# Optimization experiments

Hardware: AMD Instinct MI355X
Metric: run time of the kernel (lower is better)

## Reference

```python
"""Hybrid streaming-encoder trunk: Hymba-style parallel head groups (forgetting attention + differential attention).

Each layer is a single pre-normalised mixer sub-layer. One combined input projection produces, for the
forgetting-attention (FoX) group: q, k, v, a SiLU gate path and per-head forget-gate logits; and for the
differential-attention group: paired q/k, double-width v and a SiLU gate path. The gated outputs of both
groups are concatenated and sent through one output projection, followed by a plain residual add.
A final RMSNorm closes the trunk.

Inputs:  x (BATCH, SEQ, D_MODEL) float32 plus the per-layer parameters listed in setup_inputs().
Output:  (BATCH, SEQ, D_MODEL).
"""
import math
import jax, jax.numpy as jnp
from jax import lax

D_MODEL = 1024
BATCH = 1
SEQ = 16384
DEPTH = 1

CHUNK = 64
Q_BLOCK = 128
HEAD_DIM = 64
N_HEADS_FOX = 8
WIDTH_FOX = N_HEADS_FOX * HEAD_DIM
N_HEADS_DIFF = 4
DIFF_V_DIM = 2 * HEAD_DIM
WIDTH_DIFF = N_HEADS_DIFF * DIFF_V_DIM
WIDTH_DIFF_QK = 2 * N_HEADS_DIFF * HEAD_DIM
MIX_WIDTH = WIDTH_FOX + WIDTH_DIFF
COL_SIZES = (WIDTH_FOX, WIDTH_FOX, WIDTH_FOX, WIDTH_FOX, N_HEADS_FOX,
             WIDTH_DIFF_QK, WIDTH_DIFF_QK, WIDTH_DIFF, WIDTH_DIFF)
IN_COLS = 4 * WIDTH_FOX + N_HEADS_FOX + 2 * WIDTH_DIFF_QK + 2 * WIDTH_DIFF
ROPE_THETA = 10000.0
EPS = 1e-6
FORGET_BIAS_OFFSET = 3.0


def rms_norm(x, g):
    xf = x.astype(jnp.float32)
    y = xf * lax.rsqrt(jnp.mean(xf * xf, axis=-1, keepdims=True) + EPS)
    return (y * g.astype(jnp.float32)).astype(x.dtype)


def split_columns(h):
    outs, start = [], 0
    for size in COL_SIZES:
        outs.append(h[..., start:start + size])
        start += size
    return outs


def to_heads(t, n_heads):
    b, s, w = t.shape
    return t.reshape(b, s, n_heads, w // n_heads).transpose(0, 2, 1, 3)


def from_heads(t):
    b, h, s, d = t.shape
    return t.transpose(0, 2, 1, 3).reshape(b, s, h * d)


def rope(x, pos):
    d = x.shape[-1]
    inv_freq = ROPE_THETA ** (-jnp.arange(0, d, 2, dtype=jnp.float32) / d)
    ang = pos.astype(jnp.float32)[:, None] * inv_freq[None, :]
    cos, sin = jnp.cos(ang), jnp.sin(ang)
    xf = x.astype(jnp.float32)
    x1, x2 = xf[..., : d // 2], xf[..., d // 2:]
    out = jnp.concatenate([x1 * cos - x2 * sin, x2 * cos + x1 * sin], axis=-1)
    return out.astype(x.dtype)


def blocks_to_seq(o):
    nb, b, h, qb, d = o.shape
    return o.transpose(1, 2, 0, 3, 4).reshape(b, h, nb * qb, d)


def forgetting_attention(q, k, v, log_f):
    """FoX: softmax(q k^T / sqrt(d) + F[t] - F[s]) v with F = cumsum(log f), per-frame causal.
    q, k, v: (B, H, S, d); log_f: (B, H, S) float32."""
    seq = q.shape[2]
    scale = HEAD_DIM ** -0.5
    cum_f = jnp.cumsum(log_f, axis=-1)
    kpos = jnp.arange(seq)

    def one_block(i):
        start = i * Q_BLOCK
        qb = lax.dynamic_slice_in_dim(q, start, Q_BLOCK, axis=2)
        fq = lax.dynamic_slice_in_dim(cum_f, start, Q_BLOCK, axis=2)
        s = jnp.einsum('bhqd,bhkd->bhqk', qb, k, preferred_element_type=jnp.float32) * scale
        s = s + (fq[..., :, None] - cum_f[..., None, :])
        qpos = start + jnp.arange(Q_BLOCK)
        mask = kpos[None, :] <= qpos[:, None]
        s = jnp.where(mask, s, -jnp.inf)
        p = jax.nn.softmax(s, axis=-1)
        return jnp.einsum('bhqk,bhkd->bhqd', p.astype(v.dtype), v)

    out = lax.map(one_block, jnp.arange(seq // Q_BLOCK))
    return blocks_to_seq(out)


def differential_attention(q, k, v, lam, subln_g, lambda_init):
    """Diff-Transformer: (softmax(q1 k1^T) - lam * softmax(q2 k2^T)) v, chunk-causal mask,
    per-head RMSNorm and (1 - lambda_init) scaling.
    q, k: (B, 2H, S, d) with maps (2h, 2h+1) forming head h; v: (B, H, S, 2d)."""
    b, h2, seq, _ = q.shape
    scale = HEAD_DIM ** -0.5
    kchunk = jnp.arange(seq) // CHUNK

    def one_block(i):
        start = i * Q_BLOCK
        qb = lax.dynamic_slice_in_dim(q, start, Q_BLOCK, axis=2)
        s = jnp.einsum('bhqd,bhkd->bhqk', qb, k, preferred_element_type=jnp.float32) * scale
        qchunk = (start + jnp.arange(Q_BLOCK)) // CHUNK
        mask = kchunk[None, :] <= qchunk[:, None]
        s = jnp.where(mask, s, -jnp.inf)
        p = jax.nn.softmax(s, axis=-1).reshape(b, h2 // 2, 2, Q_BLOCK, seq)
        a = p[:, :, 0] - lam * p[:, :, 1]
        return jnp.einsum('bhqk,bhkd->bhqd', a.astype(v.dtype), v)

    out = blocks_to_seq(lax.map(one_block, jnp.arange(seq // Q_BLOCK)))
    out = rms_norm(out, subln_g)
    return (out.astype(jnp.float32) * (1.0 - lambda_init)).astype(v.dtype)


def setup_inputs(seed: int = 0) -> dict:
    key = jax.random.key(seed)
    ks = jax.random.split(key, 12)
    x = jax.random.normal(ks[0], (BATCH, SEQ, D_MODEL), jnp.float32)
    norm_g = 1.0 + 0.02 * jax.random.normal(ks[1], (DEPTH, D_MODEL), jnp.float32)
    w_in = jax.random.normal(ks[2], (DEPTH, D_MODEL, IN_COLS), jnp.float32) * D_MODEL ** -0.5
    b_forget = FORGET_BIAS_OFFSET + 0.5 * jax.random.normal(ks[3], (DEPTH, N_HEADS_FOX), jnp.float32)
    lambda_q1 = 0.1 * jax.random.normal(ks[4], (DEPTH, HEAD_DIM), jnp.float32)
    lambda_k1 = 0.1 * jax.random.normal(ks[5], (DEPTH, HEAD_DIM), jnp.float32)
    lambda_q2 = 0.1 * jax.random.normal(ks[6], (DEPTH, HEAD_DIM), jnp.float32)
    lambda_k2 = 0.1 * jax.random.normal(ks[7], (DEPTH, HEAD_DIM), jnp.float32)
    subln_g = 1.0 + 0.02 * jax.random.normal(ks[8], (DEPTH, DIFF_V_DIM), jnp.float32)
    w_out = jax.random.normal(ks[9], (DEPTH, MIX_WIDTH, D_MODEL), jnp.float32) * MIX_WIDTH ** -0.5
    final_g = 1.0 + 0.02 * jax.random.normal(ks[10], (D_MODEL,), jnp.float32)
    return {"x": x, "norm_g": norm_g, "w_in": w_in, "b_forget": b_forget,
            "lambda_q1": lambda_q1, "lambda_k1": lambda_k1,
            "lambda_q2": lambda_q2, "lambda_k2": lambda_k2,
            "subln_g": subln_g, "w_out": w_out, "final_g": final_g}


def reference(x, norm_g, w_in, b_forget, lambda_q1, lambda_k1, lambda_q2, lambda_k2,
              subln_g, w_out, final_g):
    seq = x.shape[1]
    pos = jnp.arange(seq, dtype=jnp.int32)
    h = x
    for layer in range(DEPTH):
        lambda_init = 0.8 - 0.6 * math.exp(-0.3 * layer)
        u = rms_norm(h, norm_g[layer])
        proj = jnp.einsum('bsd,dc->bsc', u, w_in[layer])
        (fq, fk, fv, fg, fz, dq, dk, dv, dg) = split_columns(proj)

        z = fz.astype(jnp.float32) + b_forget[layer].astype(jnp.float32)
        log_f = jax.nn.log_sigmoid(z).transpose(0, 2, 1)
        y_fox = forgetting_attention(to_heads(fq, N_HEADS_FOX), to_heads(fk, N_HEADS_FOX),
                                     to_heads(fv, N_HEADS_FOX), log_f)
        y_fox = from_heads(y_fox) * jax.nn.silu(fg)

        lam = (jnp.exp(jnp.sum(lambda_q1[layer].astype(jnp.float32) * lambda_k1[layer].astype(jnp.float32)))
               - jnp.exp(jnp.sum(lambda_q2[layer].astype(jnp.float32) * lambda_k2[layer].astype(jnp.float32)))
               + lambda_init)
        qd = rope(to_heads(dq, 2 * N_HEADS_DIFF), pos)
        kd = rope(to_heads(dk, 2 * N_HEADS_DIFF), pos)
        vd = to_heads(dv, N_HEADS_DIFF)
        y_diff = differential_attention(qd, kd, vd, lam, subln_g[layer], lambda_init)
        y_diff = from_heads(y_diff) * jax.nn.silu(dg)

        mixed = jnp.concatenate([y_fox, y_diff], axis=-1)
        h = h + jnp.einsum('bsc,cd->bsd', mixed, w_out[layer])
    return rms_norm(h, final_g)
```

## Files before the change

kernel.hip:

```cpp
#include <hip/hip_runtime.h>
#include <hip/hip_cooperative_groups.h>
#include <cstdio>
#include <cstdint>
namespace cg = cooperative_groups;
#ifndef MK_N_LAUNCHES
#define MK_N_LAUNCHES 1
#endif
constexpr int SEQ = 16384, DM = 1024, NCOL_IN = 4104, NPROJ = 4096;
constexpr float LOG2E = 1.4426950408889634f;
constexpr float C2F = 0.125f * 1.4426950408889634f;
constexpr float EPS = 1e-6f;
namespace pg8 {
#define PG8_LAS __attribute__((address_space(3)))
typedef unsigned short bf16_t;
typedef short bf16x8 __attribute__((ext_vector_type(8)));
typedef float f32x4 __attribute__((ext_vector_type(4)));
typedef unsigned u32x4 __attribute__((ext_vector_type(4)));
constexpr int BM = 256, BK = 64, HALF = 128, HTB = HALF * BK * 2  , STAGE_BYTES = 8 * HTB, NXCD = 8, WGM = 8;

__host__ __device__ __forceinline__ int lds_byte(int r, int c) { const int st = (r >> 4) * 2 + (c >> 5), rr = r & 15, cc = c & 31, ob = rr * 64 + cc * 2; return st * 1024 + (ob ^ (((ob >> 9) & 1) << 5)); }
__host__ __device__ __forceinline__ void stage_rc(int b, int& R, int& C) { const int st = b / 1024, sb = b % 1024, swz = sb ^ (((sb >> 9) & 1) << 5); R = (st >> 1) * 16 + swz / 64; C = (st & 1) * 32 + (swz % 64) / 2; }
__host__ __device__ __forceinline__ int perm32(int rho) { const int n = rho >> 4, i = rho & 15; return 8 * (i >> 2) + 4 * n + (i & 3); }

struct Unit { int pm, pn; };
struct Gemm { const bf16_t* A; const bf16_t* Bt; int M, N, K; };

struct StaticOrder {
    int nM, nN, nwg, G, c;
    __host__ __device__ void init(int M, int N, int G_, int c_) { nM = M / BM; nN = N / BM; nwg = nM * nN; G = G_; c = c_; }
    __host__ __device__ bool next(int i, Unit& u) const {
        const long L = (long)i * G + c; if (L >= nwg) return false;
        int wgid = (int)L; { const int q = nwg / NXCD, r = nwg % NXCD, xcd = wgid % NXCD, off = wgid / NXCD; wgid = (xcd < r ? xcd * (q + 1) : r * (q + 1) + (xcd - r) * q) + off; }
        const int nig = WGM * nN, gid = wgid / nig, fm = gid * WGM, gsz = (nM - fm) < WGM ? (nM - fm) : WGM;
        u.pm = fm + ((wgid % nig) % gsz); u.pn = (wgid % nig) / gsz; return true;
    }
    __device__ __forceinline__ void a_ready(const Unit&) const {}
    __device__ __forceinline__ void done(const Unit&) const {}
};


typedef float f32x2 __attribute__((ext_vector_type(2)));
typedef __bf16 bf16x2_t __attribute__((ext_vector_type(2)));
__device__ __forceinline__ unsigned cvt_pk_bf16(float lo, float hi) { f32x2 v = {lo, hi}; bf16x2_t b = __builtin_convertvector(v, bf16x2_t); return __builtin_bit_cast(unsigned, b); }
__device__ __forceinline__ float silu_f(float v) { return v * __builtin_amdgcn_rcpf(1.0f + __builtin_amdgcn_exp2f(-LOG2E * v)); }

struct EpiProj {
    static constexpr bool PERM = true, AFTER_DRAIN = false;
    bf16_t* P; const float* rope; unsigned* kmax;
    template <int MODE  >
    __device__ __forceinline__ void run(const f32x4 (&acc)[2][2][4][2], const Unit& u, int wr, int wc, int fr, int fq) const {
        const int row0 = u.pm * BM + wr * 64 + fr, within = 32 * (wc & 1) + 8 * fq, slot0 = 4 * u.pn + (wc >> 1);
#pragma unroll
        for (int ai = 0; ai < 2; ++ai)
#pragma unroll
            for (int m = 0; m < 4; ++m) {
                const int row = row0 + ai * HALF + m * 16;
                f32x4 c01 = {1.f, 0.f, 1.f, 0.f}, c23 = {1.f, 0.f, 1.f, 0.f};
                if (MODE >= 3) { const f32x4* rp = (const f32x4*)(rope + ((size_t)row * 32 + 16 * (wc & 1) + 4 * fq) * 2); c01 = rp[0]; c23 = rp[1]; }
#pragma unroll
                for (int bj = 0; bj < 2; ++bj) {
                    f32x4 v0 = acc[ai][bj][m][0], v1 = acc[ai][bj][m][1];
                    if (MODE >= 3) {
                        f32x4 r0, r1;
                        r0[0] = v0[0] * c01[0] - v0[1] * c01[1]; r0[1] = v0[1] * c01[0] + v0[0] * c01[1];
                        r0[2] = v0[2] * c01[2] - v0[3] * c01[3]; r0[3] = v0[3] * c01[2] + v0[2] * c01[3];
                        r1[0] = v1[0] * c23[0] - v1[1] * c23[1]; r1[1] = v1[1] * c23[0] + v1[0] * c23[1];
                        r1[2] = v1[2] * c23[2] - v1[3] * c23[3]; r1[3] = v1[3] * c23[2] + v1[2] * c23[3];
                        v0 = r0; v1 = r1;
                    }
                    if (MODE == 1 || MODE == 4) { v0 = v0 * C2F; v1 = v1 * C2F; }
                    if (MODE == 2) { v0[0] = silu_f(v0[0]); v0[1] = silu_f(v0[1]); v0[2] = silu_f(v0[2]); v0[3] = silu_f(v0[3]);
                                     v1[0] = silu_f(v1[0]); v1[1] = silu_f(v1[1]); v1[2] = silu_f(v1[2]); v1[3] = silu_f(v1[3]); }
                    u32x4 w; w.x = cvt_pk_bf16(v0[0], v0[1]); w.y = cvt_pk_bf16(v0[2], v0[3]); w.z = cvt_pk_bf16(v1[0], v1[1]); w.w = cvt_pk_bf16(v1[2], v1[3]);
                    *(u32x4*)(P + ((size_t)(slot0 + 2 * bj) * SEQ + row) * 64 + within) = w;
                }
            }
    }
    __device__ __forceinline__ void operator()(const f32x4 (&acc)[2][2][4][2], const Unit& u, int wr, int wc, int fr, int fq) const {
        const int g = u.pn >> 1;
        if (g == 0) run<1>(acc, u, wr, wc, fr, fq);
        else if (g == 3 || g == 7) run<2>(acc, u, wr, wc, fr, fq);
        else if (g == 4) run<4>(acc, u, wr, wc, fr, fq);
        else if (g == 5) run<3>(acc, u, wr, wc, fr, fq);
        else run<0>(acc, u, wr, wc, fr, fq);
        if (g == 1) {
            const int lane = fr + 16 * fq;
#pragma unroll
            for (int bj = 0; bj < 2; ++bj) { float mx = 0.f;
#pragma unroll
                for (int ai = 0; ai < 2; ++ai)
#pragma unroll
                    for (int m = 0; m < 4; ++m) { const f32x4 v0 = acc[ai][bj][m][0], v1 = acc[ai][bj][m][1];
                        float ss = (v0[0] * v0[0] + v0[1] * v0[1]) + (v0[2] * v0[2] + v0[3] * v0[3]) + (v1[0] * v1[0] + v1[1] * v1[1]) + (v1[2] * v1[2] + v1[3] * v1[3]);
                        ss += __shfl_xor(ss, 16); ss += __shfl_xor(ss, 32); mx = __builtin_fmaxf(mx, ss); }
                mx = __builtin_fmaxf(mx, __shfl_xor(mx, 1)); mx = __builtin_fmaxf(mx, __shfl_xor(mx, 2)); mx = __builtin_fmaxf(mx, __shfl_xor(mx, 4)); mx = __builtin_fmaxf(mx, __shfl_xor(mx, 8));
                if (lane == 0) atomicMax(kmax + (((u.pn - 2) * 4 + 2 * bj + (wc >> 1)) * 2 + (wc & 1)), __float_as_uint(mx)); }
        }
    }
};

struct EpiOut {
    static constexpr bool PERM = false, AFTER_DRAIN = false;
    const float* x; float* out; float* rowss;
    __device__ __forceinline__ void operator()(const f32x4 (&acc)[2][2][4][2], const Unit& u, int wr, int wc, int fr, int fq) const {
        const int col0 = u.pn * BM + wc * 32 + 4 * fq;
#pragma unroll
        for (int ai = 0; ai < 2; ++ai)
#pragma unroll
            for (int m = 0; m < 4; ++m) {
                const int row = u.pm * BM + ai * HALF + wr * 64 + m * 16 + fr; const size_t off = (size_t)row * DM + col0; float ss = 0.f;
#pragma unroll
                for (int bj = 0; bj < 2; ++bj)
#pragma unroll
                    for (int n = 0; n < 2; ++n) { const f32x4 xv = *(const f32x4*)(x + off + bj * HALF + n * 16); const f32x4 h = xv + acc[ai][bj][m][n];
                        *(f32x4*)(out + off + bj * HALF + n * 16) = h; ss += (h[0] * h[0] + h[1] * h[1]) + (h[2] * h[2] + h[3] * h[3]); }
                ss += __shfl_xor(ss, 16); ss += __shfl_xor(ss, 32);
                if (fq == 0) unsafeAtomicAdd(rowss + row, ss);
            }
    }
};

template <class Epi, class Sched, bool ALIGN_EPI = false, bool SP2 = false>
__device__ __forceinline__ void gemm_phase(PG8_LAS unsigned char* lds, const Gemm g, const Sched& S, const Epi& E) {
    const int tid = threadIdx.x, wid = __builtin_amdgcn_readfirstlane(tid >> 6), lane = tid & 63, wr = wid >> 2, wc = wid & 3, fr = lane & 15, fq = lane >> 4;
    const int K = g.K, nt = K / BK;
    unsigned voffA[2], voffB[2];
#pragma unroll
    for (int i = 0; i < 2; ++i) { int R, C; stage_rc(tid * 16 + i * 8192, R, C); const int Rb = Epi::PERM ? ((R & ~31) + perm32(R & 31)) : R;
        voffA[i] = (unsigned)(R * K + C) * 2u; voffB[i] = (unsigned)(Rb * K + C) * 2u; }
    const size_t kstep = (size_t)(BK * 2);
    const size_t hstep = (size_t)HALF * K * 2;
    const size_t tstep = 2 * hstep;
    const unsigned ldsw = (unsigned)wid * 1024u;
    const int aoff = lds_byte(wr * 64 + fr, fq * 8), boff = lds_byte(wc * 32 + fr, fq * 8);
#define PG8_SA(b, h) (((b) * 2 + (h)) * HTB)
#define PG8_SB(b, h) ((4 + (b) * 2 + (h)) * HTB)
#define PG8_STAGE(bufoff, gbase, voff) do { _Pragma("unroll") for (int _i = 0; _i < 2; ++_i) \
        __builtin_amdgcn_global_load_lds((const unsigned*)((const char*)(gbase) + (voff)[_i]), (PG8_LAS unsigned*)(lds + (bufoff) + ldsw + _i * 8192), 16, 0, 0); } while (0)
#define PG8_LDA(dst, b, h) do { _Pragma("unroll") for (int m = 0; m < 4; ++m) _Pragma("unroll") for (int k = 0; k < 2; ++k) dst[m][k] = *(const PG8_LAS bf16x8*)(lds + PG8_SA(b, h) + aoff + m * 2048 + k * 1024); } while (0)
#define PG8_LDB(dst, b, h) do { _Pragma("unroll") for (int n = 0; n < 2; ++n) _Pragma("unroll") for (int k = 0; k < 2; ++k) dst[n][k] = *(const PG8_LAS bf16x8*)(lds + PG8_SB(b, h) + boff + n * 2048 + k * 1024); } while (0)
#define PG8_MMA(ai, bj, At, Bt) do { __builtin_amdgcn_s_setprio(1); _Pragma("unroll") for (int m = 0; m < 4; ++m) _Pragma("unroll") for (int n = 0; n < 2; ++n) _Pragma("unroll") for (int k = 0; k < 2; ++k) \
        acc[ai][bj][m][n] = __builtin_amdgcn_mfma_f32_16x16x32_bf16(Bt[n][k], At[m][k], acc[ai][bj][m][n], 0, 0, 0); __builtin_amdgcn_s_setprio(0); } while (0)
#define PG8_WAIT_V(n) asm volatile("s_waitcnt vmcnt(" #n ")" ::: "memory")
#define PG8_WAIT_L(n) asm volatile("s_waitcnt lgkmcnt(" #n ")" ::: "memory")
#define PG8_BAR __builtin_amdgcn_s_barrier()
#define PG8_SCHED __builtin_amdgcn_sched_barrier(0)
    Unit cur, nxt; int ui = 0;
    if (!S.next(0, cur)) return;
    f32x4 acc[2][2][4][2];
#pragma unroll
    for (int a = 0; a < 2; ++a)
#pragma unroll
        for (int b = 0; b < 2; ++b)
#pragma unroll
            for (int m = 0; m < 4; ++m)
#pragma unroll
                for (int n = 0; n < 2; ++n) acc[a][b][m][n] = (f32x4){0.f, 0.f, 0.f, 0.f};
    bf16x8 At[4][2], B0[2][2], B1[2][2];
    const char* cA = (const char*)g.A + (size_t)cur.pm * tstep; const char* cB = (const char*)g.Bt + (size_t)cur.pn * tstep;
    S.a_ready(cur);
    if constexpr (SP2) {
        PG8_STAGE(PG8_SB(0, 0), cB, voffB); PG8_STAGE(PG8_SB(0, 1), cB + hstep, voffB); PG8_STAGE(PG8_SA(0, 0), cA, voffA); PG8_STAGE(PG8_SA(0, 1), cA + hstep, voffA);
        if (wr == 1) PG8_BAR;
        PG8_WAIT_V(2); PG8_BAR;
        PG8_STAGE(PG8_SB(1, 0), cB + kstep, voffB); PG8_STAGE(PG8_SA(1, 0), cA + kstep, voffA); PG8_STAGE(PG8_SB(1, 1), cB + hstep + kstep, voffB);
        PG8_WAIT_V(6); PG8_BAR;
    } else {
        PG8_STAGE(PG8_SB(0, 0), cB, voffB); PG8_STAGE(PG8_SA(0, 0), cA, voffA); PG8_STAGE(PG8_SB(0, 1), cB + hstep, voffB); PG8_STAGE(PG8_SA(0, 1), cA + hstep, voffA);
        if (wr == 1) PG8_BAR;
        PG8_WAIT_V(4); PG8_BAR;
        PG8_STAGE(PG8_SB(1, 0), cB + kstep, voffB); PG8_STAGE(PG8_SA(1, 0), cA + kstep, voffA); PG8_STAGE(PG8_SB(1, 1), cB + hstep + kstep, voffB);
        PG8_WAIT_V(6); PG8_BAR;
    }
    for (;;) {
        const bool has_next = S.next(ui + 1, nxt);
        const char* nA = has_next ? (const char*)g.A + (size_t)nxt.pm * tstep : cA; const char* nB = has_next ? (const char*)g.Bt + (size_t)nxt.pn * tstep : cB;
        for (int t = 0; t < nt; t += 2) {
            const bool last = (t == nt - 2);
            const char* a1 = cA + (size_t)(t + 1) * kstep;
            const char* a2 = last ? nA : cA + (size_t)(t + 2) * kstep; const char* b2 = last ? nB : cB + (size_t)(t + 2) * kstep;
            const char* a3 = a2 + kstep; const char* b3 = b2 + kstep;
            if (last && has_next) S.a_ready(nxt);
            if constexpr (SP2) {
            PG8_LDB(B0, 0, 0); PG8_LDB(B1, 0, 1); PG8_SCHED; PG8_LDA(At, 0, 0); PG8_STAGE(PG8_SA(1, 1), a1 + hstep, voffA);
            PG8_WAIT_V(8); PG8_WAIT_L(0); PG8_BAR; PG8_MMA(0, 0, At, B0); PG8_MMA(0, 1, At, B1); PG8_BAR; PG8_SCHED;
            PG8_LDA(At, 0, 1); PG8_STAGE(PG8_SB(0, 0), b2, voffB); PG8_STAGE(PG8_SB(0, 1), b2 + hstep, voffB); PG8_STAGE(PG8_SA(0, 0), a2, voffA);
            PG8_WAIT_V(8); PG8_WAIT_L(0); PG8_BAR; PG8_MMA(1, 0, At, B0); PG8_MMA(1, 1, At, B1); PG8_BAR; PG8_SCHED;
            PG8_LDB(B0, 1, 0); PG8_LDB(B1, 1, 1); PG8_SCHED; PG8_LDA(At, 1, 0); PG8_STAGE(PG8_SA(0, 1), a2 + hstep, voffA);
            PG8_WAIT_V(8); PG8_WAIT_L(0); PG8_BAR; PG8_MMA(0, 0, At, B0); PG8_MMA(0, 1, At, B1); PG8_BAR; PG8_SCHED;
            PG8_LDA(At, 1, 1); PG8_STAGE(PG8_SB(1, 0), b3, voffB); PG8_STAGE(PG8_SB(1, 1), b3 + hstep, voffB); PG8_STAGE(PG8_SA(1, 0), a3, voffA);
            PG8_WAIT_V(8); PG8_WAIT_L(0); PG8_BAR; PG8_MMA(1, 0, At, B0); PG8_MMA(1, 1, At, B1); PG8_BAR; PG8_SCHED;
            } else {
            PG8_LDB(B0, 0, 0); PG8_SCHED; PG8_LDA(At, 0, 0); PG8_STAGE(PG8_SA(1, 1), a1 + hstep, voffA);
            PG8_WAIT_L(8); PG8_BAR; PG8_WAIT_L(0); PG8_MMA(0, 0, At, B0); PG8_BAR; PG8_SCHED;
            PG8_LDB(B1, 0, 1); PG8_STAGE(PG8_SB(0, 0), b2, voffB);
            PG8_BAR; PG8_WAIT_L(0); PG8_MMA(0, 1, At, B1); PG8_BAR;
            PG8_LDA(At, 0, 1); PG8_STAGE(PG8_SA(0, 0), a2, voffA);
            PG8_BAR; PG8_WAIT_L(0); PG8_MMA(1, 0, At, B0); PG8_BAR; PG8_SCHED;
            PG8_STAGE(PG8_SB(0, 1), b2 + hstep, voffB);
            PG8_WAIT_V(6); PG8_BAR; PG8_MMA(1, 1, At, B1); PG8_BAR;
            PG8_LDB(B0, 1, 0); PG8_SCHED; PG8_LDA(At, 1, 0); PG8_STAGE(PG8_SA(0, 1), a2 + hstep, voffA);
            PG8_WAIT_L(8); PG8_BAR; PG8_WAIT_L(0); PG8_MMA(0, 0, At, B0); PG8_BAR; PG8_SCHED;
            PG8_LDB(B1, 1, 1); PG8_STAGE(PG8_SB(1, 0), b3, voffB);
            PG8_BAR; PG8_WAIT_L(0); PG8_MMA(0, 1, At, B1); PG8_BAR;
            PG8_LDA(At, 1, 1); PG8_STAGE(PG8_SA(1, 0), a3, voffA);
            PG8_BAR; PG8_WAIT_L(0); PG8_MMA(1, 0, At, B0); PG8_BAR; PG8_SCHED;
            PG8_STAGE(PG8_SB(1, 1), b3 + hstep, voffB);
            PG8_WAIT_V(6); PG8_BAR; PG8_MMA(1, 1, At, B1); PG8_BAR;
            }
        }
        if constexpr (ALIGN_EPI) { if (wr == 0) PG8_BAR; }
        if constexpr (!Epi::AFTER_DRAIN) { E(acc, cur, wr, wc, fr, fq); S.done(cur); }
        if (!has_next) break;
#pragma unroll
        for (int a = 0; a < 2; ++a)
#pragma unroll
            for (int b = 0; b < 2; ++b)
#pragma unroll
                for (int m = 0; m < 4; ++m)
#pragma unroll
                    for (int n = 0; n < 2; ++n) acc[a][b][m][n] = (f32x4){0.f, 0.f, 0.f, 0.f};
        cur = nxt; cA = nA; cB = nB; ++ui;
        if constexpr (ALIGN_EPI) { if (wr == 1) PG8_BAR; }
    }
    PG8_WAIT_V(0);
    if constexpr (!ALIGN_EPI) { if (wr == 0) PG8_BAR; }
    PG8_BAR;
    if constexpr (Epi::AFTER_DRAIN) { E.fused(acc, cur, wr, wc, fr, fq, lds, wid, lane); S.done(cur); }
#undef PG8_SA
#undef PG8_SB
#undef PG8_STAGE
#undef PG8_LDA
#undef PG8_LDB
#undef PG8_MMA
#undef PG8_WAIT_V
#undef PG8_WAIT_L
#undef PG8_BAR
#undef PG8_SCHED
}
}

namespace att {
#define LAS __attribute__((address_space(3)))
typedef unsigned short bf16_t;
typedef short bf16x8 __attribute__((ext_vector_type(8)));
typedef short s16x4 __attribute__((ext_vector_type(4)));
typedef short v4i16_t __attribute__((ext_vector_type(4)));
typedef float f32x16 __attribute__((ext_vector_type(16)));
typedef float f32x4 __attribute__((ext_vector_type(4)));
typedef float f32x2 __attribute__((ext_vector_type(2)));
typedef unsigned u32x4 __attribute__((ext_vector_type(4)));
typedef __bf16 bf16x2_t __attribute__((ext_vector_type(2)));
constexpr int K_OFF = 0, V_OFF = 16384, G_OFF = 49152, FLAG_OFF = 49664, WSF_OFF = 50176, OST_OFF = 53248, ATT_BYTES = OST_OFF + 8 * 8192;
constexpr float THR = 8.0f;
__device__ __forceinline__ int crow(int r, int hi) { return (r & 3) + 8 * (r >> 2) + 4 * hi; }
__device__ __forceinline__ unsigned cvtpk(float lo, float hi) { f32x2 v = {lo, hi}; bf16x2_t b = __builtin_convertvector(v, bf16x2_t); return __builtin_bit_cast(unsigned, b); }
__device__ __forceinline__ void glds16(const void* g, unsigned lds_dst) { unsigned keep;
    asm volatile("s_mov_b32 %0, m0\n\ts_mov_b32 m0, %2\n\ts_nop 0\n\tglobal_load_lds_dwordx4 %1, off\n\ts_mov_b32 m0, %0" : "=&s"(keep) : "v"(g), "s"(lds_dst) : "memory"); }
__device__ __forceinline__ void glds4(const void* g, unsigned lds_dst) { unsigned keep;
    asm volatile("s_mov_b32 %0, m0\n\ts_mov_b32 m0, %2\n\ts_nop 0\n\tglobal_load_lds_dword %1, off\n\ts_mov_b32 m0, %0" : "=&s"(keep) : "v"(g), "s"(lds_dst) : "memory"); }
#define ATT_WAIT_BAR0() asm volatile("s_waitcnt vmcnt(0) lgkmcnt(0)\n\ts_barrier" ::: "memory")
#define ATT_MFMA(a, b, c) __builtin_amdgcn_mfma_f32_32x32x16_bf16(a, b, c, 0, 0, 0)
__device__ __forceinline__ s16x4 vtr(LAS const unsigned char* p) { return __builtin_bit_cast(s16x4, __builtin_amdgcn_ds_read_tr16_b64_v4i16((LAS v4i16_t*)p)); }
__device__ __forceinline__ float rowmax32(const f32x16& p0, const f32x16& p1) {
    float a = __builtin_fmaxf(p0[0], p1[0]);
#pragma unroll
    for (int r = 1; r < 16; ++r) a = __builtin_fmaxf(__builtin_fmaxf(a, p0[r]), p1[r]);
    auto rr = __builtin_amdgcn_permlane32_swap(__float_as_uint(a), __float_as_uint(a), false, false);
    return __builtin_fmaxf(__uint_as_float(rr[0]), __uint_as_float(rr[1]));
}
__device__ __forceinline__ float halfsum(float v) {
    auto rr = __builtin_amdgcn_permlane32_swap(__float_as_uint(v), __float_as_uint(v), false, false);
    return __uint_as_float(rr[0]) + __uint_as_float(rr[1]);
}

template <int DV, bool FOX>
__device__ __forceinline__ void attn_pass(LAS unsigned char* lds, const bf16_t* __restrict__ Qh, const bf16_t* __restrict__ Kh, const bf16_t* __restrict__ Va, const bf16_t* __restrict__ Vb,
                                          const float* __restrict__ Gh, const unsigned* __restrict__ kmx, int qb, f32x16 (&o)[DV / 32], float& l_out) {
    const int tid = threadIdx.x, lane = tid & 63, r32 = lane & 31, hi = lane >> 5;
    const int w = __builtin_amdgcn_readfirstlane(tid >> 6);
    const int q0 = qb * 256, NTu = 4 * qb + 4, my_nt = 4 * qb + (w >> 1) + 1;
    const unsigned lds0 = (unsigned)(uintptr_t)lds;
    LAS float* wsf = (LAS float*)(lds + WSF_OFF) + w * 64;
    const bf16_t* ksrc = Kh + (size_t)lane * 64 + w * 8;
    const size_t voff = (size_t)(16 * (w & 3) + (lane >> 2)) * 64 + (w >> 2) * 32 + (lane & 3) * 8;
    const bf16_t* vsrcA = Va + voff; const bf16_t* vsrcB = (DV == 128) ? Vb + voff : Va;
    const unsigned kdst = lds0 + K_OFF + w * 1024, vdstA = lds0 + V_OFF + w * 1024, vdstB = lds0 + V_OFF + (w + 8) * 1024, gdst = lds0 + G_OFF;
#define ATT_DMA(t, sl) do { const size_t to_ = (size_t)(t) * 4096; \
        glds16(ksrc + to_, (unsigned)__builtin_amdgcn_readfirstlane(kdst + (sl) * 8192)); \
        glds16(vsrcA + to_, (unsigned)__builtin_amdgcn_readfirstlane(vdstA + (sl) * 16384)); \
        if (DV == 128) glds16(vsrcB + to_, (unsigned)__builtin_amdgcn_readfirstlane(vdstB + (sl) * 16384)); \
        if (FOX) { if (w == 0) glds4(Gh + (size_t)(t) * 64 + lane, (unsigned)__builtin_amdgcn_readfirstlane(gdst + (sl) * 256)); } } while (0)
    ATT_DMA(FOX ? NTu - 1 : 0, 0);
    bf16x8 qr[4];
    { const bf16_t* Qw = Qh + (size_t)(q0 + 32 * w + r32) * 64 + hi * 8;
#pragma unroll
      for (int d0 = 0; d0 < 4; ++d0) qr[d0] = *(const bf16x8*)(Qw + d0 * 16); }
    const float gq = FOX ? Gh[q0 + 32 * w + r32] : 0.f;
    float bq = 0.f;
    if (FOX) { float n1 = 0.f, n2 = 0.f;
#pragma unroll
        for (int e = 0; e < 8; ++e) { const float a0 = __uint_as_float((unsigned)(unsigned short)qr[0][e] << 16), a1 = __uint_as_float((unsigned)(unsigned short)qr[1][e] << 16),
                                                  a2 = __uint_as_float((unsigned)(unsigned short)qr[2][e] << 16), a3 = __uint_as_float((unsigned)(unsigned short)qr[3][e] << 16);
            n1 += a0 * a0 + a1 * a1; n2 += a2 * a2 + a3 * a3; }
        n1 = halfsum(n1); n2 = halfsum(n2);
        const unsigned k1 = __hip_atomic_load(kmx, __ATOMIC_RELAXED, __HIP_MEMORY_SCOPE_AGENT), k2 = __hip_atomic_load(kmx + 1, __ATOMIC_RELAXED, __HIP_MEMORY_SCOPE_AGENT);
        bq = 1.01f * (sqrtf(n1) * sqrtf(__uint_as_float(k1)) + sqrtf(n2) * sqrtf(__uint_as_float(k2))); }
    float cref = gq;
    f32x16 cinit;
#pragma unroll
    for (int r = 0; r < 16; ++r) cinit[r] = gq;
    float l = 0.f;
#pragma unroll
    for (int d = 0; d < DV / 32; ++d)
#pragma unroll
        for (int r = 0; r < 16; ++r) o[d][r] = 0.f;
    bool first = true;
    for (int i = 0; i < NTu; ++i) {
        ATT_WAIT_BAR0();
        const int t = FOX ? NTu - 1 - i : i, sl = i & 1;
        if (FOX && i > 0) {
            const u32x4 fa = *(LAS const u32x4*)(lds + FLAG_OFF + (sl ^ 1) * 32), fb = *(LAS const u32x4*)(lds + FLAG_OFF + (sl ^ 1) * 32 + 16);
            const unsigned all_ = (fa.x & fa.y) & (fa.z & fa.w) & (fb.x & fb.y) & (fb.z & fb.w);
            if (__builtin_amdgcn_readfirstlane(all_) != 0u) break;
        }
        unsigned done_w = 0u;
        if (i + 1 < NTu) ATT_DMA(FOX ? t - 1 : t + 1, sl ^ 1);
        if (t < my_nt) {
            LAS const unsigned char* kp = lds + K_OFF + sl * 8192 + hi * 1024 + r32 * 16;
            f32x16 p0, p1;
#pragma unroll
            for (int d0 = 0; d0 < 4; ++d0) {
                const bf16x8 b0 = *(LAS const bf16x8*)(kp + d0 * 2048), b1 = *(LAS const bf16x8*)(kp + d0 * 2048 + 512);
                if (d0 == 0) { p0 = ATT_MFMA(b0, qr[0], cinit); p1 = ATT_MFMA(b1, qr[0], cinit); }
                else { p0 = ATT_MFMA(b0, qr[d0], p0); p1 = ATT_MFMA(b1, qr[d0], p1); }
            }
            if (FOX) {
                LAS const float* gp = (LAS const float*)(lds + G_OFF + sl * 256) + 4 * hi;
#pragma unroll
                for (int g = 0; g < 4; ++g) { const f32x4 a = *(LAS const f32x4*)(gp + 8 * g), b = *(LAS const f32x4*)(gp + 32 + 8 * g);
#pragma unroll
                    for (int e = 0; e < 4; ++e) { p0[4 * g + e] -= a[e]; p1[4 * g + e] -= b[e]; } }
                if (t == my_nt - 1) {
                    const int lim = 32 * (w & 1) + r32;
#pragma unroll
                    for (int r = 0; r < 16; ++r) { const int kk = crow(r, hi); if (kk > lim) p0[r] = -INFINITY; if (kk + 32 > lim) p1[r] = -INFINITY; }
                }
            }
            const float rm = rowmax32(p0, p1);
            if (first || __any(rm > THR)) {
                const float dl = first ? rm : __builtin_fmaxf(rm, 0.f);
                p0 = p0 - dl; p1 = p1 - dl; cinit = cinit - dl; cref -= dl;
                if (!first) {
                    const float f = __builtin_amdgcn_exp2f(-dl); l *= f;
                    if (hi == 0) wsf[r32] = f;
                    __builtin_amdgcn_fence(__ATOMIC_RELEASE, "wavefront");
#pragma unroll
                    for (int r = 0; r < 16; ++r) { const float fr_ = wsf[crow(r, hi)];
#pragma unroll
                        for (int d = 0; d < DV / 32; ++d) o[d][r] *= fr_; }
                }
                first = false;
            }
            float sacc = 0.f;
#pragma unroll
            for (int r = 0; r < 16; ++r) { p0[r] = __builtin_amdgcn_exp2f(p0[r]); p1[r] = __builtin_amdgcn_exp2f(p1[r]); sacc += p0[r] + p1[r]; }
            l += sacc;
            u32x4 pw[4];
#pragma unroll
            for (int s = 0; s < 2; ++s) {
                pw[s]     = (u32x4){cvtpk(p0[8 * s], p0[8 * s + 1]), cvtpk(p0[8 * s + 2], p0[8 * s + 3]), cvtpk(p0[8 * s + 4], p0[8 * s + 5]), cvtpk(p0[8 * s + 6], p0[8 * s + 7])};
                pw[2 + s] = (u32x4){cvtpk(p1[8 * s], p1[8 * s + 1]), cvtpk(p1[8 * s + 2], p1[8 * s + 3]), cvtpk(p1[8 * s + 4], p1[8 * s + 5]), cvtpk(p1[8 * s + 6], p1[8 * s + 7])};
            }
            LAS const unsigned char* vp = lds + V_OFF + sl * 16384 + ((lane >> 4) & 1) * 32 + (lane & 3) * 8 + (4 * hi + ((lane & 15) >> 2)) * 64;
#pragma unroll
            for (int d = 0; d < DV / 32; ++d)
#pragma unroll
                for (int s = 0; s < 4; ++s) {
                    const s16x4 lo = vtr(vp + d * 4096 + s * 1024), hh = vtr(vp + d * 4096 + s * 1024 + 512);
                    const bf16x8 vf = (bf16x8){lo[0], lo[1], lo[2], lo[3], hh[0], hh[1], hh[2], hh[3]};
                    o[d] = ATT_MFMA(__builtin_bit_cast(bf16x8, pw[s]), vf, o[d]);
                }
            if (FOX) {
                const float gt0 = *(LAS const float*)(lds + G_OFF + sl * 256);
                done_w = __all((bq - gt0) + cref + 160.0f < 0.f) ? 1u : 0u;
            }
        }
        if (FOX) { if (lane == 0) *(LAS unsigned*)(lds + FLAG_OFF + sl * 32 + w * 4) = done_w; }
    }
    ATT_WAIT_BAR0();
    l_out = halfsum(l);
#undef ATT_DMA
}

__device__ __forceinline__ void row_recip(LAS float* wsf, float l, int r32, int hi, float (&rli)[16]) {
    if (hi == 0) wsf[32 + r32] = l;
    __builtin_amdgcn_fence(__ATOMIC_RELEASE, "wavefront");
#pragma unroll
    for (int r = 0; r < 16; ++r) rli[r] = __builtin_amdgcn_rcpf(wsf[32 + crow(r, hi)]);
}
__device__ __forceinline__ void stage_gate_store(LAS float* stg, const f32x16& a0, const f32x16& a1, int lane, int r32, int hi,
                                                 const bf16_t* __restrict__ gate  , bf16_t* __restrict__ outp  ) {
#pragma unroll
    for (int r = 0; r < 16; ++r) { const int orow = crow(r, hi); stg[orow * 64 + r32] = a0[r]; stg[orow * 64 + 32 + r32] = a1[r]; }
    __builtin_amdgcn_fence(__ATOMIC_RELEASE, "wavefront");
#pragma unroll
    for (int i = 0; i < 4; ++i) {
        const int row = i * 8 + (lane >> 3), ch = lane & 7;
        const f32x4 x0 = *(LAS const f32x4*)(stg + row * 64 + ch * 8), x1 = *(LAS const f32x4*)(stg + row * 64 + ch * 8 + 4);
        const u32x4 gv = *(const u32x4*)(gate + (size_t)row * 64 + ch * 8);
        u32x4 ov;
        ov.x = cvtpk(x0[0] * __uint_as_float(gv.x << 16), x0[1] * __uint_as_float(gv.x & 0xffff0000u));
        ov.y = cvtpk(x0[2] * __uint_as_float(gv.y << 16), x0[3] * __uint_as_float(gv.y & 0xffff0000u));
        ov.z = cvtpk(x1[0] * __uint_as_float(gv.z << 16), x1[1] * __uint_as_float(gv.z & 0xffff0000u));
        ov.w = cvtpk(x1[2] * __uint_as_float(gv.w << 16), x1[3] * __uint_as_float(gv.w & 0xffff0000u));
        *(u32x4*)(outp + (size_t)row * DM + ch * 8) = ov;
    }
    __builtin_amdgcn_fence(__ATOMIC_RELEASE, "wavefront");
}

__device__ __forceinline__ const bf16_t* slot_ptr(const bf16_t* P, int s) { return P + (size_t)s * SEQ * 64; }

__device__ __forceinline__ void fox_unit(LAS unsigned char* lds, const bf16_t* P, const float* G, const unsigned* kmax, bf16_t* MIXED, int h, int qb) {
    const int tid = threadIdx.x, lane = tid & 63, r32 = lane & 31, hi = lane >> 5; const int w = __builtin_amdgcn_readfirstlane(tid >> 6);
    f32x16 o[2]; float l;
    attn_pass<64, true>(lds, slot_ptr(P, h), slot_ptr(P, 8 + h), slot_ptr(P, 16 + h), nullptr, G + (size_t)h * SEQ, kmax + 2 * h, qb, o, l);
    LAS float* wsf = (LAS float*)(lds + WSF_OFF) + w * 64; float rli[16];
    row_recip(wsf, l, r32, hi, rli);
#pragma unroll
    for (int r = 0; r < 16; ++r) { o[0][r] *= rli[r]; o[1][r] *= rli[r]; }
    const int row0 = qb * 256 + 32 * w;
    stage_gate_store((LAS float*)(lds + OST_OFF + w * 8192), o[0], o[1], lane, r32, hi, slot_ptr(P, 24 + h) + (size_t)row0 * 64, MIXED + (size_t)row0 * DM + h * 64);
}

constexpr size_t OBUF_MAP_FLOATS = (size_t)4 * 64 * 8 * 64 * 64;
__device__ __forceinline__ void diff_unit(LAS unsigned char* lds, volatile LAS int* misc, const bf16_t* P, bf16_t* MIXED, float* obuf, unsigned* tick, float lam, const float* __restrict__ subln_g, int mp, int qb) {
    const int tid = threadIdx.x, lane = tid & 63, r32 = lane & 31, hi = lane >> 5; const int w = __builtin_amdgcn_readfirstlane(tid >> 6);
    const int hd = mp >> 1, m = mp & 1;
    LAS float* wsf = (LAS float*)(lds + WSF_OFF) + w * 64; float rli[16];
    f32x16 o[4]; float l;
    attn_pass<128, false>(lds, slot_ptr(P, 32 + mp), slot_ptr(P, 40 + mp), slot_ptr(P, 48 + 2 * hd), slot_ptr(P, 49 + 2 * hd), nullptr, nullptr, qb, o, l);
    row_recip(wsf, l, r32, hi, rli);
    const size_t rec = (((size_t)(hd * 64 + qb) * 8 + w) * 64 + lane) * 64;
    f32x4* mine = (f32x4*)(obuf + (size_t)m * OBUF_MAP_FLOATS + rec);
    const f32x4* other = (const f32x4*)(obuf + (size_t)(m ^ 1) * OBUF_MAP_FLOATS + rec);
#pragma unroll
    for (int d = 0; d < 4; ++d)
#pragma unroll
        for (int r = 0; r < 16; ++r) o[d][r] *= rli[r];
#pragma unroll
    for (int d = 0; d < 4; ++d)
#pragma unroll
        for (int r4 = 0; r4 < 4; ++r4) mine[d * 4 + r4] = (f32x4){o[d][4 * r4], o[d][4 * r4 + 1], o[d][4 * r4 + 2], o[d][4 * r4 + 3]};
    asm volatile("s_waitcnt vmcnt(0)" ::: "memory");
    __syncthreads();
    if (tid == 0) { __builtin_amdgcn_fence(__ATOMIC_RELEASE, "agent"); asm volatile("s_waitcnt vmcnt(0)" ::: "memory");
                    misc[1] = (int)__hip_atomic_fetch_add(tick + hd * 64 + qb, 1u, __ATOMIC_RELAXED, __HIP_MEMORY_SCOPE_AGENT); }
    __syncthreads();
    if (misc[1] == 0) return;
    if (tid == 0) { __builtin_amdgcn_fence(__ATOMIC_ACQUIRE, "agent"); asm volatile("s_waitcnt vmcnt(0)" ::: "memory"); }
    __syncthreads();
    const float ca = (m == 0) ? 1.0f : -lam, cb = (m == 0) ? -lam : 1.0f;
    float ss[16];
#pragma unroll
    for (int r = 0; r < 16; ++r) ss[r] = 0.f;
#pragma unroll
    for (int d = 0; d < 4; ++d) {
#pragma unroll
        for (int r4 = 0; r4 < 4; ++r4) { const f32x4 sv = other[d * 4 + r4];
#pragma unroll
            for (int e = 0; e < 4; ++e) { const int r = 4 * r4 + e; const float v = ca * o[d][r] + cb * sv[e]; o[d][r] = v; ss[r] += v * v; } }
        asm volatile("" ::: "memory");
    }
#pragma unroll
    for (int r = 0; r < 16; ++r) { float s_ = ss[r]; s_ += __shfl_xor(s_, 1); s_ += __shfl_xor(s_, 2); s_ += __shfl_xor(s_, 4); s_ += __shfl_xor(s_, 8); s_ += __shfl_xor(s_, 16);
        ss[r] = __builtin_amdgcn_rsqf(s_ * (1.0f / 128.0f) + EPS) * 0.8f; }
#pragma unroll
    for (int d = 0; d < 4; ++d) { const float gs = subln_g[32 * d + r32];
#pragma unroll
        for (int r = 0; r < 16; ++r) o[d][r] *= ss[r] * gs; }
    const int row0 = qb * 256 + 32 * w;
    LAS float* stg = (LAS float*)(lds + OST_OFF + w * 8192);
    stage_gate_store(stg, o[0], o[1], lane, r32, hi, slot_ptr(P, 56 + 2 * hd) + (size_t)row0 * 64, MIXED + (size_t)row0 * DM + 512 + hd * 128);
    stage_gate_store(stg, o[2], o[3], lane, r32, hi, slot_ptr(P, 57 + 2 * hd) + (size_t)row0 * 64, MIXED + (size_t)row0 * DM + 512 + hd * 128 + 64);
}
#undef LAS
}
#define LAS __attribute__((address_space(3)))
#define XB_TMO      128
#define XB_XCNT(j)  (256  + 64 * (j))
#define XB_XSUB(j)  (1280 + 64 * (j))
#define XB_XGEN(j)  (2304 + 64 * (j))
#define XB_TOP      3328
#define XB_TOPGEN   3392
#define XCD_BAR_WORDS 3456
#define XB_SPIN_CAP (1u << 18)

__device__ __forceinline__ unsigned xb_ld(unsigned* p)              { return __hip_atomic_load(p, __ATOMIC_RELAXED, __HIP_MEMORY_SCOPE_AGENT); }
__device__ __forceinline__ unsigned xb_add(unsigned* p, unsigned v) { return __hip_atomic_fetch_add(p, v, __ATOMIC_RELAXED, __HIP_MEMORY_SCOPE_AGENT); }
__device__ __forceinline__ unsigned xb_xcc_id() { return (unsigned)__builtin_amdgcn_s_getreg((3 << 11) | 20) & 0xFu; }
#define XB_SPIN(cond, bar) do { unsigned _sp = 0; while (cond) { __builtin_amdgcn_s_sleep(1); \
    if ((++_sp & 255u) == 0u) { if (xb_ld(&(bar)[XB_TMO])) break; if (_sp > XB_SPIN_CAP) { atomicAdd(&(bar)[XB_TMO], 1u); break; } } } } while (0)

struct XcdBarrier {
    unsigned* bar; unsigned x;
    volatile LAS unsigned* st;
};

__device__ __forceinline__ XcdBarrier xcd_barrier_post(unsigned* bar, volatile LAS unsigned* st) {
    XcdBarrier b; b.bar = bar; b.x = xb_xcc_id(); b.st = st;
    if (threadIdx.x == 0) (void)xb_add(&bar[XB_XCNT(b.x)], 1u);
    return b;
}
__device__ __forceinline__ void xcd_barrier_complete(unsigned* bar, unsigned x, unsigned& nloc, unsigned& nx) {
    const unsigned G = gridDim.x * gridDim.y * gridDim.z;
    unsigned sum, cnt, mine, sp = 0u;
    for (;;) {
        sum = 0u; cnt = 0u; mine = 0u;
#pragma unroll
        for (unsigned j = 0; j < 16; ++j) { const unsigned c = xb_ld(&bar[XB_XCNT(j)]); sum += c; cnt += (c > 0u) ? 1u : 0u; mine = (j == x) ? c : mine; }
        if (sum == G) break;
        __builtin_amdgcn_s_sleep(1);
        if ((++sp & 255u) == 0u) { if (xb_ld(&bar[XB_TMO])) break; if (sp > XB_SPIN_CAP) { atomicAdd(&bar[XB_TMO], 1u); break; } }
    }
    nloc = mine > 0u ? mine : 1u; nx = cnt > 0u ? cnt : 1u;
}

__device__ __forceinline__ void xcd_barrier(const XcdBarrier& b) {
    asm volatile("s_waitcnt vmcnt(0)" ::: "memory");
    __syncthreads();
    if (threadIdx.x == 0) {
        unsigned* bar = b.bar;
        __builtin_amdgcn_s_waitcnt(0);
        unsigned nloc = b.st[0], nx = b.st[1];
        if (nloc == 0u) { xcd_barrier_complete(bar, b.x, nloc, nx); b.st[0] = nloc; b.st[1] = nx; }
        const unsigned old = xb_add(&bar[XB_XSUB(b.x)], 1u);
        const unsigned gen = old / nloc;
        if (old + 1u == (gen + 1u) * nloc) {
            __builtin_amdgcn_fence(__ATOMIC_RELEASE, "agent");
            asm volatile("s_waitcnt vmcnt(0)" ::: "memory");
            const unsigned og = xb_add(&bar[XB_TOP], 1u);
            const unsigned tg = og / nx;
            if (og + 1u == (tg + 1u) * nx) xb_add(&bar[XB_TOPGEN], 1u);
            else XB_SPIN(xb_ld(&bar[XB_TOPGEN]) == tg, bar);
            __builtin_amdgcn_fence(__ATOMIC_ACQUIRE, "agent");
            xb_add(&bar[XB_XGEN(b.x)], 1u);
            asm volatile("s_waitcnt vmcnt(0)" ::: "memory");
        } else {
            XB_SPIN(xb_ld(&bar[XB_XGEN(b.x)]) == gen, bar);
            __builtin_amdgcn_fence(__ATOMIC_ACQUIRE, "agent");
            asm volatile("s_waitcnt vmcnt(0)" ::: "memory");
        }
    }
    __syncthreads();
}
#undef LAS

#define LAS __attribute__((address_space(3)))
typedef unsigned short bf16;
typedef float f32x4 __attribute__((ext_vector_type(4)));
typedef unsigned v4u __attribute__((ext_vector_type(4)));
constexpr int NWAVES = 8;
constexpr size_t MiB = 1u << 20;
constexpr size_t WS_CTL = 0, CTL_ZERO_BYTES = 1 * MiB;
constexpr size_t WS_WIN = 1 * MiB;
constexpr size_t WS_WOUT = 9 * MiB;
constexpr size_t WS_ROPE = 11 * MiB;
constexpr size_t WS_LOGF = 15 * MiB;
constexpr size_t WS_G = 15 * MiB + 512 * 1024;
constexpr size_t WS_U = 16 * MiB;
constexpr size_t WS_PROJ = 48 * MiB;
constexpr size_t WS_STASH = 176 * MiB;
constexpr size_t WS_END = 240 * MiB;
constexpr int CW_QUEUE = 0, CW_KMAX = 64, CW_TICK = 128, CW_BAR = 4096;
#ifndef USE_CG_SYNC
#define USE_CG_SYNC 0
#endif
constexpr size_t CTL_ROWSS = 65536;
constexpr int RING_BYTES = 131072, MISC_OFF = RING_BYTES, LDS_BYTES = 147456;
static_assert(att::ATT_BYTES <= RING_BYTES, "attention LDS map");

__device__ __forceinline__ unsigned f2bf(float f) { unsigned u = __builtin_bit_cast(unsigned, f); return (u + 0x7fffu + ((u >> 16) & 1u)) >> 16; }
__device__ __forceinline__ unsigned pk2(float lo, float hi) { return f2bf(lo) | (f2bf(hi) << 16); }
__device__ __forceinline__ float wave_sum(float v) {
#pragma unroll
    for (int o = 1; o < 64; o <<= 1) v += __shfl_xor(v, o);
    return v;
}
__device__ __forceinline__ int orig_col(int n) {
    const int g = n >> 9, wi = n & 511; const int base = g * 512 + (g >= 4 ? 8 : 0);
    if (g == 4 || g == 5) { const int head = wi >> 6, j = wi & 63; return base + head * 64 + (j >> 1) + 32 * (j & 1); }
    return base + wi;
}
__device__ __forceinline__ void transpose_item(const float* __restrict__ W, int ldw, int K, bf16* __restrict__ WT, LAS float* scr, int item, int nblk, int lane, bool permuted) {
    const int kb = item / nblk, nb = item % nblk, k0 = 64 * kb, n0 = 32 * nb;
    const int col = permuted ? orig_col(n0 + (lane & 31)) : n0 + (lane & 31);
#pragma unroll 8
    for (int i = 0; i < 32; ++i) { const int kk = 2 * i + (lane >> 5); scr[kk * 33 + (lane & 31)] = W[(size_t)(k0 + kk) * ldw + col]; }
    asm volatile("s_waitcnt lgkmcnt(0)" ::: "memory");
    const int c = lane & 7;
#pragma unroll
    for (int j = 0; j < 4; ++j) { const int n = (lane >> 3) + 8 * j; const LAS float* s = scr + (8 * c) * 33 + n;
        v4u o; o.x = pk2(s[0 * 33], s[1 * 33]); o.y = pk2(s[2 * 33], s[3 * 33]); o.z = pk2(s[4 * 33], s[5 * 33]); o.w = pk2(s[6 * 33], s[7 * 33]);
        *(v4u*)(WT + (size_t)(n0 + n) * K + k0 + 8 * c) = o; }
    asm volatile("s_waitcnt lgkmcnt(0)" ::: "memory");
}
__device__ const float ROPE_INVF[32] = {
    1.000000000e+00f, 7.498942018e-01f, 5.623413324e-01f, 4.216965139e-01f, 3.162277639e-01f, 2.371373773e-01f, 1.778279394e-01f, 1.333521456e-01f,
    1.000000015e-01f, 7.498942316e-02f, 5.623413250e-02f, 4.216964915e-02f, 3.162277490e-02f, 2.371373773e-02f, 1.778279431e-02f, 1.333521400e-02f,
    9.999999776e-03f, 7.498942316e-03f, 5.623413250e-03f, 4.216964822e-03f, 3.162277630e-03f, 2.371373819e-03f, 1.778279431e-03f, 1.333521446e-03f,
    1.000000047e-03f, 7.498941850e-04f, 5.623413017e-04f, 4.216965172e-04f, 3.162277571e-04f, 2.371373703e-04f, 1.778279402e-04f, 1.333521504e-04f };
__device__ __forceinline__ void sincos_acc(float ang, float& c, float& s) {
    const double x = (double)ang; const double kq = __builtin_rint(x * 0.63661977236758134308);
    double r = __builtin_fma(-kq, 1.57079632679489655800, x); r = __builtin_fma(-kq, 6.12323399573676603587e-17, r);
    const double r2 = r * r;
    double sp = -1.0 / 1307674368000.0; sp = sp * r2 + 1.0 / 6227020800.0; sp = sp * r2 - 1.0 / 39916800.0; sp = sp * r2 + 1.0 / 362880.0; sp = sp * r2 - 1.0 / 5040.0; sp = sp * r2 + 1.0 / 120.0; sp = sp * r2 - 1.0 / 6.0;
    const double sn = r + r * r2 * sp;
    double cp = 1.0 / 20922789888000.0; cp = cp * r2 - 1.0 / 87178291200.0; cp = cp * r2 + 1.0 / 479001600.0; cp = cp * r2 - 1.0 / 3628800.0; cp = cp * r2 + 1.0 / 40320.0; cp = cp * r2 - 1.0 / 720.0; cp = cp * r2 + 1.0 / 24.0; cp = cp * r2 - 0.5;
    const double cs = 1.0 + r2 * cp;
    const int q = ((int)kq) & 3;
    const double co = (q == 0) ? cs : (q == 1) ? -sn : (q == 2) ? -cs : sn;
    const double so = (q == 0) ? sn : (q == 1) ? cs : (q == 2) ? -sn : -cs;
    c = (float)co; s = (float)so;
}

struct Args { const float* in[11]; float* out; unsigned char* ws; int ph_lo, ph_hi; };

__global__ void __launch_bounds__(NWAVES * 64, 2) hymba_fwd(Args args) {
    extern __shared__ __attribute__((aligned(16))) unsigned char lds_raw[];
    LAS unsigned char* lds = (LAS unsigned char*)lds_raw;
    volatile LAS int* MISC = (volatile LAS int*)(lds + MISC_OFF);
    const int tid = threadIdx.x, lane = tid & 63, wave = __builtin_amdgcn_readfirstlane(tid >> 6);
    const int G = gridDim.x, bx = blockIdx.x;
    unsigned char* ws = args.ws;
    const float* x = args.in[0]; const float* norm_g = args.in[1]; const float* w_in = args.in[2]; const float* b_forget = args.in[3];
    const float* lq1 = args.in[4]; const float* lk1 = args.in[5]; const float* lq2 = args.in[6]; const float* lk2 = args.in[7];
    const float* subln_g = args.in[8]; const float* w_out = args.in[9]; const float* final_g = args.in[10];
    float* out = args.out;
    unsigned* ctl = (unsigned*)(ws + WS_CTL); float* rowss = (float*)(ws + WS_CTL + CTL_ROWSS);
    bf16* Wt_in = (bf16*)(ws + WS_WIN); bf16* Wt_out = (bf16*)(ws + WS_WOUT); float* rope = (float*)(ws + WS_ROPE);
    float* LOGF = (float*)(ws + WS_LOGF); float* GC = (float*)(ws + WS_G);
    bf16* U = (bf16*)(ws + WS_U); bf16* MIXED = (bf16*)(ws + WS_U); bf16* PROJ = (bf16*)(ws + WS_PROJ); float* STASH = (float*)(ws + WS_STASH);
    const int lo = args.ph_lo, hi_ph = args.ph_hi;
#ifndef PH_MASK
#define PH_MASK 31
#endif
#define IN(k) (((PH_MASK >> (k)) & 1) && lo <= (k) && (k) < hi_ph)
#if USE_CG_SYNC
#define GRID_SYNC(k) do { if (IN(k) && IN((k) + 1)) cg::this_grid().sync(); } while (0)
#else
    for (int u_ = tid; u_ < 64; u_ += NWAVES * 64) ((LAS unsigned*)(lds + MISC_OFF))[u_] = 0u;
    __syncthreads();
    XcdBarrier bar = xcd_barrier_post(ctl + CW_BAR, (volatile LAS unsigned*)(lds + MISC_OFF) + 8);
#define GRID_SYNC(k) do { if (IN(k) && IN((k) + 1)) xcd_barrier(bar); } while (0)
#endif

    if (IN(0)) {
        const int gw = bx * NWAVES + wave, NGW = G * NWAVES;
        LAS float* scr = (LAS float*)(lds + wave * 16384);
        constexpr int I_IN = (DM / 64) * (NPROJ / 32), I_OUT = (DM / 64) * (DM / 32);
        for (int it = gw; it < I_IN + I_OUT; it += NGW) {
            if (it < I_IN) transpose_item(w_in, NCOL_IN, DM, Wt_in, scr, it, NPROJ / 32, lane, true);
            else transpose_item(w_out, DM, DM, Wt_out, scr, it - I_IN, DM / 32, lane, false);
        }
        for (int idx = bx * (NWAVES * 64) + tid; idx < SEQ * 32; idx += G * NWAVES * 64) {
            const int pos = idx >> 5, i = idx & 31; const float ang = (float)pos * ROPE_INVF[i]; float c, s; sincos_acc(ang, c, s);
            *(float2*)(rope + (size_t)idx * 2) = make_float2(c, s);
        }
        __syncthreads();
        LAS float* wfz = (LAS float*)lds;
        for (int k = tid; k < DM; k += NWAVES * 64) { const int j = k >> 8, l = (k & 255) >> 2, e = k & 3; const float* src = w_in + (size_t)k * NCOL_IN + 2048;
            const f32x4 a = *(const f32x4*)src, b = *(const f32x4*)(src + 4); LAS f32x4* d = (LAS f32x4*)(wfz + ((j * 4 + e) * 64 + l) * 8); d[0] = a; d[1] = b; }
        __syncthreads();
        f32x4 gv[4];
#pragma unroll
        for (int j = 0; j < 4; ++j) gv[j] = ((const f32x4*)norm_g)[lane + 64 * j];
        const float bz = b_forget[lane & 7];
        for (int m = gw; m < SEQ; m += NGW) {
            const f32x4* xr = (const f32x4*)(x + (size_t)m * DM) + lane;
            f32x4 v[4]; float s2 = 0.f;
#pragma unroll
            for (int j = 0; j < 4; ++j) { v[j] = xr[64 * j]; s2 += (v[j].x * v[j].x + v[j].y * v[j].y) + (v[j].z * v[j].z + v[j].w * v[j].w); }
            const float rstd = 1.0f / sqrtf(wave_sum(s2) * (1.0f / DM) + EPS);
            unsigned long long* o8 = (unsigned long long*)(U + (size_t)m * DM) + lane;
            float za[8];
#pragma unroll
            for (int c = 0; c < 8; ++c) za[c] = 0.f;
#pragma unroll
            for (int j = 0; j < 4; ++j) { v[j] = v[j] * rstd * gv[j];
                o8[64 * j] = (unsigned long long)pk2(v[j].x, v[j].y) | ((unsigned long long)pk2(v[j].z, v[j].w) << 32);
#pragma unroll
                for (int e = 0; e < 4; ++e) { const LAS f32x4* wp = (const LAS f32x4*)(wfz + ((j * 4 + e) * 64 + lane) * 8); const f32x4 wa = wp[0], wb = wp[1]; const float uv = v[j][e];
                    za[0] += uv * wa.x; za[1] += uv * wa.y; za[2] += uv * wa.z; za[3] += uv * wa.w; za[4] += uv * wb.x; za[5] += uv * wb.y; za[6] += uv * wb.z; za[7] += uv * wb.w; } }
#pragma unroll
            for (int c = 0; c < 8; ++c) za[c] = wave_sum(za[c]);
            const int c = lane & 7;
            float z = (c == 0) ? za[0] : (c == 1) ? za[1] : (c == 2) ? za[2] : (c == 3) ? za[3] : (c == 4) ? za[4] : (c == 5) ? za[5] : (c == 6) ? za[6] : za[7];
            z += bz;
            const float ls = (z >= 0.f) ? -log1pf(expf(-z)) : z - log1pf(expf(z));
            if (lane < 8) LOGF[(size_t)c * SEQ + m] = ls * LOG2E;
        }
    }
    GRID_SYNC(0);

    if (IN(1)) {
        if (bx < 8) {
            const float* lf = LOGF + (size_t)bx * SEQ + tid * 32; float* gc = GC + (size_t)bx * SEQ + tid * 32;
            double p[32]; double run = 0.0;
#pragma unroll
            for (int q = 0; q < 8; ++q) { const f32x4 a = ((const f32x4*)lf)[q];
                run += (double)a.x; p[4 * q] = run; run += (double)a.y; p[4 * q + 1] = run; run += (double)a.z; p[4 * q + 2] = run; run += (double)a.w; p[4 * q + 3] = run; }
            double sc = run;
#pragma unroll
            for (int o = 1; o < 64; o <<= 1) { const double n = __shfl_up(sc, o); if (lane >= o) sc += n; }
            LAS double* wt = (LAS double*)lds;
            if (lane == 63) wt[wave] = sc;
            __syncthreads();
            double base = sc - run;
            for (int q = 0; q < wave; ++q) base += wt[q];
#pragma unroll
            for (int q = 0; q < 8; ++q) { f32x4 o; o.x = (float)(base + p[4 * q]); o.y = (float)(base + p[4 * q + 1]); o.z = (float)(base + p[4 * q + 2]); o.w = (float)(base + p[4 * q + 3]); ((f32x4*)gc)[q] = o; }
            __syncthreads();
        }
        pg8::Gemm g{U, Wt_in, SEQ, NPROJ, DM}; pg8::StaticOrder S; S.init(SEQ, NPROJ, G, bx);
        pg8::EpiProj E{PROJ, rope, ctl + CW_KMAX};
        pg8::gemm_phase<pg8::EpiProj, pg8::StaticOrder, true, true>(lds, g, S, E);
    }
    GRID_SYNC(1);

    if (IN(2)) {
        const float lam = __expf(wave_sum(lq1[lane] * lk1[lane])) - __expf(wave_sum(lq2[lane] * lk2[lane])) + 0.2f;
        for (;;) {
            if (tid == 0) MISC[0] = (int)atomicAdd(ctl + CW_QUEUE, 1u);
            __syncthreads();
            const int idx = MISC[0];
            __syncthreads();
            if (idx >= 1024) break;
            if (idx < 512) att::diff_unit(lds, MISC, PROJ, MIXED, STASH, ctl + CW_TICK, lam, subln_g, idx & 7, 63 - (idx >> 3));
            else att::fox_unit(lds, PROJ, GC, ctl + CW_KMAX, MIXED, (idx - 512) & 7, 63 - ((idx - 512) >> 3));
        }
    }
    GRID_SYNC(2);

    if (IN(3)) {
        pg8::Gemm g{MIXED, Wt_out, SEQ, DM, DM}; pg8::StaticOrder S; S.init(SEQ, DM, G, bx);
        pg8::EpiOut E{x, out, rowss};
        pg8::gemm_phase<pg8::EpiOut, pg8::StaticOrder, false, true>(lds, g, S, E);
    }
    GRID_SYNC(3);

    if (IN(4)) {
        const int gw = bx * NWAVES + wave, NGW = G * NWAVES;
        f32x4 gv[4];
#pragma unroll
        for (int j = 0; j < 4; ++j) gv[j] = ((const f32x4*)final_g)[lane + 64 * j];
        for (int m = gw; m < SEQ; m += NGW) {
            const float rstd = 1.0f / sqrtf(rowss[m] * (1.0f / DM) + EPS);
            f32x4* hr = (f32x4*)(out + (size_t)m * DM) + lane;
#pragma unroll
            for (int j = 0; j < 4; ++j) hr[64 * j] = hr[64 * j] * rstd * gv[j];
        }
    }
#undef IN
#undef GRID_SYNC
}

extern "C" void kernel_launch(void* const* d_in, const int* in_sizes, int n_in, void* d_out, int out_size, void* d_ws, size_t ws_size, hipStream_t stream) {
    static int grid = 0;
    if (grid == 0) {
        if (n_in != 11 || in_sizes[0] != SEQ * DM || out_size != SEQ * DM || ws_size < WS_END) { fprintf(stderr, "kernel_launch: unexpected shapes (n_in %d, ws %zu)\n", n_in, ws_size); grid = -1; return; }
        int dev = 0, cus = 0, per_cu = 0;
        if (hipGetDevice(&dev) != hipSuccess || hipDeviceGetAttribute(&cus, hipDeviceAttributeMultiprocessorCount, dev) != hipSuccess) { grid = -1; return; }
        if (hipFuncSetAttribute((const void*)hymba_fwd, hipFuncAttributeMaxDynamicSharedMemorySize, LDS_BYTES) != hipSuccess) { fprintf(stderr, "kernel_launch: hipFuncSetAttribute failed\n"); grid = -1; return; }
        if (hipOccupancyMaxActiveBlocksPerMultiprocessor(&per_cu, (const void*)hymba_fwd, NWAVES * 64, LDS_BYTES) != hipSuccess || per_cu < 1) { fprintf(stderr, "kernel_launch: occupancy query says %d\n", per_cu); per_cu = 1; }
        (void)hipGetLastError();
        grid = cus;
    }
    if (grid < 0) return;
    (void)hipMemsetAsync((char*)d_ws + WS_CTL, 0, CTL_ZERO_BYTES, stream);
    Args a{};
    for (int i = 0; i < 11; ++i) a.in[i] = (const float*)d_in[i];
    a.out = (float*)d_out; a.ws = (unsigned char*)d_ws;
#if MK_N_LAUNCHES == 1
    a.ph_lo = 0; a.ph_hi = 5;
    void* kargs[] = {&a};
#if USE_CG_SYNC
    hipError_t e = hipLaunchCooperativeKernel((const void*)hymba_fwd, dim3(grid), dim3(NWAVES * 64), kargs, LDS_BYTES, stream);
    if (e != hipSuccess) fprintf(stderr, "kernel_launch: cooperative launch failed: %s (grid %d)\n", hipGetErrorString(e), grid);
#else
    (void)kargs; hipLaunchKernelGGL(hymba_fwd, dim3(grid), dim3(NWAVES * 64), LDS_BYTES, stream, a);
#endif
#else
    for (int ph = 0; ph < 5; ++ph) { a.ph_lo = ph; a.ph_hi = ph + 1; hipLaunchKernelGGL(hymba_fwd, dim3(grid), dim3(NWAVES * 64), LDS_BYTES, stream, a); }
#endif
}
```

Measured before the change: 1.007 ms.

## Triple-buffer attention K/V rings and add a hand-scheduled differential-attention pass

The attention loop moves from a two-slot K/V ring to a three-slot ring. K and V are prefetched two tiles ahead, and separate V waits let the QK^T and PV phases overlap with the DMA. A new dedicated differential-attention pass (attp::diff_pass) has a manually interleaved MFMA/exp/V-read schedule pinned with sched_barrier. The work queue now splits the diff units into two halves around the FoX units, and the diff combine condition changes to a parity check. Probe macros for timing experiments are added too, but they are off by default. The extra LDS slots and the rigid instruction schedule raise register and LDS pressure, and the new synchronisation is more complex.

Result: faster. 903.2 us (-10.3%).

```diff
diff --git a/kernel.hip b/kernel.hip
--- a/kernel.hip
+++ b/kernel.hip
@@ -3,6 +3,9 @@
 #include <cstdio>
 #include <cstdint>
 namespace cg = cooperative_groups;
+#ifndef PROBE
+#define PROBE 0
+#endif
 #ifndef MK_N_LAUNCHES
 #define MK_N_LAUNCHES 1
 #endif
@@ -122,7 +125,8 @@
 
 template <class Epi, class Sched, bool ALIGN_EPI = false, bool SP2 = false>
 __device__ __forceinline__ void gemm_phase(PG8_LAS unsigned char* lds, const Gemm g, const Sched& S, const Epi& E) {
-    const int tid = threadIdx.x, wid = __builtin_amdgcn_readfirstlane(tid >> 6), lane = tid & 63, wr = wid >> 2, wc = wid & 3, fr = lane & 15, fq = lane >> 4;
+    int tid_ = threadIdx.x; asm volatile("" : "+v"(tid_));
+    const int tid = tid_, wid = __builtin_amdgcn_readfirstlane(tid >> 6), lane = tid & 63, wr = wid >> 2, wc = wid & 3, fr = lane & 15, fq = lane >> 4;
     const int K = g.K, nt = K / BK;
     unsigned voffA[2], voffB[2];
 #pragma unroll
@@ -251,16 +255,22 @@
 typedef float f32x2 __attribute__((ext_vector_type(2)));
 typedef unsigned u32x4 __attribute__((ext_vector_type(4)));
 typedef __bf16 bf16x2_t __attribute__((ext_vector_type(2)));
-constexpr int K_OFF = 0, V_OFF = 16384, G_OFF = 49152, FLAG_OFF = 49664, WSF_OFF = 50176, OST_OFF = 53248, ATT_BYTES = OST_OFF + 8 * 8192;
+constexpr int KSLOT = 8192, VSLOT = 16384;
+constexpr int K_OFF = 0, V_OFF = 3 * KSLOT, G_OFF = 86016, FLAG_OFF = G_OFF + 1024, WSF_OFF = FLAG_OFF + 256, RING_END = WSF_OFF + 8 * 256;
+constexpr int OST_OFF = 0, ATT_BYTES = RING_END;
+static_assert(OST_OFF + 8 * 8192 <= G_OFF && V_OFF + 3 * VSLOT <= G_OFF, "the output stages and the rings must stay clear of the G ring / flags / wsf words");
 constexpr float THR = 8.0f;
 __device__ __forceinline__ int crow(int r, int hi) { return (r & 3) + 8 * (r >> 2) + 4 * hi; }
 __device__ __forceinline__ unsigned cvtpk(float lo, float hi) { f32x2 v = {lo, hi}; bf16x2_t b = __builtin_convertvector(v, bf16x2_t); return __builtin_bit_cast(unsigned, b); }
 __device__ __forceinline__ void glds16(const void* g, unsigned lds_dst) { unsigned keep;
     asm volatile("s_mov_b32 %0, m0\n\ts_mov_b32 m0, %2\n\ts_nop 0\n\tglobal_load_lds_dwordx4 %1, off\n\ts_mov_b32 m0, %0" : "=&s"(keep) : "v"(g), "s"(lds_dst) : "memory"); }
+__device__ __forceinline__ void glds16s(const void* sbase, unsigned voff, unsigned lds_dst) { unsigned keep;
+    asm volatile("s_mov_b32 %0, m0\n\ts_mov_b32 m0, %3\n\ts_nop 0\n\tglobal_load_lds_dwordx4 %1, %2\n\ts_mov_b32 m0, %0" : "=&s"(keep) : "v"(voff), "s"(sbase), "s"(lds_dst) : "memory"); }
 __device__ __forceinline__ void glds4(const void* g, unsigned lds_dst) { unsigned keep;
     asm volatile("s_mov_b32 %0, m0\n\ts_mov_b32 m0, %2\n\ts_nop 0\n\tglobal_load_lds_dword %1, off\n\ts_mov_b32 m0, %0" : "=&s"(keep) : "v"(g), "s"(lds_dst) : "memory"); }
 #define ATT_WAIT_BAR0() asm volatile("s_waitcnt vmcnt(0) lgkmcnt(0)\n\ts_barrier" ::: "memory")
 #define ATT_MFMA(a, b, c) __builtin_amdgcn_mfma_f32_32x32x16_bf16(a, b, c, 0, 0, 0)
+#define ATT_SBAR() __builtin_amdgcn_sched_barrier(0)
 __device__ __forceinline__ s16x4 vtr(LAS const unsigned char* p) { return __builtin_bit_cast(s16x4, __builtin_amdgcn_ds_read_tr16_b64_v4i16((LAS v4i16_t*)p)); }
 __device__ __forceinline__ float rowmax32(const f32x16& p0, const f32x16& p1) {
     float a = __builtin_fmaxf(p0[0], p1[0]);
@@ -277,7 +287,7 @@
 template <int DV, bool FOX>
 __device__ __forceinline__ void attn_pass(LAS unsigned char* lds, const bf16_t* __restrict__ Qh, const bf16_t* __restrict__ Kh, const bf16_t* __restrict__ Va, const bf16_t* __restrict__ Vb,
                                           const float* __restrict__ Gh, const unsigned* __restrict__ kmx, int qb, f32x16 (&o)[DV / 32], float& l_out) {
-    const int tid = threadIdx.x, lane = tid & 63, r32 = lane & 31, hi = lane >> 5;
+    int tid_ = threadIdx.x; asm volatile("" : "+v"(tid_)); const int tid = tid_, lane = tid & 63, r32 = lane & 31, hi = lane >> 5;
     const int w = __builtin_amdgcn_readfirstlane(tid >> 6);
     const int q0 = qb * 256, NTu = 4 * qb + 4, my_nt = 4 * qb + (w >> 1) + 1;
     const unsigned lds0 = (unsigned)(uintptr_t)lds;
@@ -286,12 +296,14 @@
     const size_t voff = (size_t)(16 * (w & 3) + (lane >> 2)) * 64 + (w >> 2) * 32 + (lane & 3) * 8;
     const bf16_t* vsrcA = Va + voff; const bf16_t* vsrcB = (DV == 128) ? Vb + voff : Va;
     const unsigned kdst = lds0 + K_OFF + w * 1024, vdstA = lds0 + V_OFF + w * 1024, vdstB = lds0 + V_OFF + (w + 8) * 1024, gdst = lds0 + G_OFF;
-#define ATT_DMA(t, sl) do { const size_t to_ = (size_t)(t) * 4096; \
-        glds16(ksrc + to_, (unsigned)__builtin_amdgcn_readfirstlane(kdst + (sl) * 8192)); \
-        glds16(vsrcA + to_, (unsigned)__builtin_amdgcn_readfirstlane(vdstA + (sl) * 16384)); \
-        if (DV == 128) glds16(vsrcB + to_, (unsigned)__builtin_amdgcn_readfirstlane(vdstB + (sl) * 16384)); \
-        if (FOX) { if (w == 0) glds4(Gh + (size_t)(t) * 64 + lane, (unsigned)__builtin_amdgcn_readfirstlane(gdst + (sl) * 256)); } } while (0)
-    ATT_DMA(FOX ? NTu - 1 : 0, 0);
+#define ATT_TILE(i) (FOX ? NTu - 1 - (i) : (i))
+#define ATT_DMA_K(i, sl) do { const int t_ = ATT_TILE(i); glds16(ksrc + (size_t)t_ * 4096, (unsigned)__builtin_amdgcn_readfirstlane(kdst + (sl) * KSLOT)); \
+        if (FOX) { if (w == 0) glds4(Gh + (size_t)t_ * 64 + lane, (unsigned)__builtin_amdgcn_readfirstlane(gdst + (sl) * 256)); } } while (0)
+#define ATT_DMA_V(i, sl) do { const size_t to_ = (size_t)ATT_TILE(i) * 4096; glds16(vsrcA + to_, (unsigned)__builtin_amdgcn_readfirstlane(vdstA + (sl) * VSLOT)); \
+        if (DV == 128) glds16(vsrcB + to_, (unsigned)__builtin_amdgcn_readfirstlane(vdstB + (sl) * VSLOT)); } while (0)
+#define ATT_BAR() asm volatile("s_waitcnt lgkmcnt(0)\n\ts_barrier" ::: "memory")
+#define ATT_WAITV_BAR(tail) do { if (tail) asm volatile("s_waitcnt vmcnt(0)" ::: "memory"); else if (DV == 128) asm volatile("s_waitcnt vmcnt(3)" ::: "memory"); else asm volatile("s_waitcnt vmcnt(2)" ::: "memory"); ATT_BAR(); } while (0)
+    ATT_DMA_K(0, 0); ATT_DMA_V(0, 0); ATT_DMA_K(1, 1); ATT_DMA_V(1, 1);
     bf16x8 qr[4];
     { const bf16_t* Qw = Qh + (size_t)(q0 + 32 * w + r32) * 64 + hi * 8;
 #pragma unroll
@@ -316,31 +328,40 @@
 #pragma unroll
         for (int r = 0; r < 16; ++r) o[d][r] = 0.f;
     bool first = true;
+    asm volatile("" : "+v"(qr[0]), "+v"(qr[1]), "+v"(qr[2]), "+v"(qr[3]));
+    asm volatile("s_waitcnt vmcnt(0)" ::: "memory"); ATT_BAR();
+    if (w >= 4) ATT_BAR();
+    int sl = 0, sl2 = 2;
     for (int i = 0; i < NTu; ++i) {
-        ATT_WAIT_BAR0();
-        const int t = FOX ? NTu - 1 - i : i, sl = i & 1;
+        const int t = ATT_TILE(i);
         if (FOX && i > 0) {
-            const u32x4 fa = *(LAS const u32x4*)(lds + FLAG_OFF + (sl ^ 1) * 32), fb = *(LAS const u32x4*)(lds + FLAG_OFF + (sl ^ 1) * 32 + 16);
+            const int fs = (sl == 0) ? 2 : sl - 1;
+            const u32x4 fa = *(LAS const u32x4*)(lds + FLAG_OFF + fs * 32), fb = *(LAS const u32x4*)(lds + FLAG_OFF + fs * 32 + 16);
             const unsigned all_ = (fa.x & fa.y) & (fa.z & fa.w) & (fb.x & fb.y) & (fb.z & fb.w);
             if (__builtin_amdgcn_readfirstlane(all_) != 0u) break;
         }
-        unsigned done_w = 0u;
-        if (i + 1 < NTu) ATT_DMA(FOX ? t - 1 : t + 1, sl ^ 1);
-        if (t < my_nt) {
-            LAS const unsigned char* kp = lds + K_OFF + sl * 8192 + hi * 1024 + r32 * 16;
-            f32x16 p0, p1;
-#pragma unroll
-            for (int d0 = 0; d0 < 4; ++d0) {
-                const bf16x8 b0 = *(LAS const bf16x8*)(kp + d0 * 2048), b1 = *(LAS const bf16x8*)(kp + d0 * 2048 + 512);
-                if (d0 == 0) { p0 = ATT_MFMA(b0, qr[0], cinit); p1 = ATT_MFMA(b1, qr[0], cinit); }
-                else { p0 = ATT_MFMA(b0, qr[d0], p0); p1 = ATT_MFMA(b1, qr[d0], p1); }
-            }
+        const bool tail = (i + 2 >= NTu);
+        const bool act = (t < my_nt);
+        if (!tail) ATT_DMA_K(i + 2, sl2);
+        unsigned done_w = 0u; bool resc = false; u32x4 pw[4];
+        if (act) {
+            LAS const unsigned char* kp = lds + K_OFF + sl * KSLOT + hi * 1024 + r32 * 16;
+            f32x16 p0, p1; bf16x8 kf[8]; f32x4 ga[4], gb[4];
+#pragma unroll
+            for (int d0 = 0; d0 < 4; ++d0) { kf[2 * d0] = *(LAS const bf16x8*)(kp + d0 * 2048); kf[2 * d0 + 1] = *(LAS const bf16x8*)(kp + d0 * 2048 + 512); }
+            ATT_SBAR();
+            asm volatile("" : "+v"(kf[0]), "+v"(kf[1])); p0 = ATT_MFMA(kf[0], qr[0], cinit); p1 = ATT_MFMA(kf[1], qr[0], cinit); ATT_SBAR();
+            asm volatile("" : "+v"(kf[2]), "+v"(kf[3])); p0 = ATT_MFMA(kf[2], qr[1], p0); p1 = ATT_MFMA(kf[3], qr[1], p1); ATT_SBAR();
+            asm volatile("" : "+v"(kf[4]), "+v"(kf[5])); p0 = ATT_MFMA(kf[4], qr[2], p0); p1 = ATT_MFMA(kf[5], qr[2], p1); ATT_SBAR();
+            asm volatile("" : "+v"(kf[6]), "+v"(kf[7])); p0 = ATT_MFMA(kf[6], qr[3], p0); p1 = ATT_MFMA(kf[7], qr[3], p1); ATT_SBAR();
             if (FOX) {
-                LAS const float* gp = (LAS const float*)(lds + G_OFF + sl * 256) + 4 * hi;
-#pragma unroll
-                for (int g = 0; g < 4; ++g) { const f32x4 a = *(LAS const f32x4*)(gp + 8 * g), b = *(LAS const f32x4*)(gp + 32 + 8 * g);
-#pragma unroll
-                    for (int e = 0; e < 4; ++e) { p0[4 * g + e] -= a[e]; p1[4 * g + e] -= b[e]; } }
+                { LAS const float* gp = (LAS const float*)(lds + G_OFF + sl * 256) + 4 * hi;
+#pragma unroll
+                  for (int g = 0; g < 4; ++g) { ga[g] = *(LAS const f32x4*)(gp + 8 * g); gb[g] = *(LAS const f32x4*)(gp + 32 + 8 * g); } }
+#pragma unroll
+                for (int g = 0; g < 4; ++g) {
+#pragma unroll
+                    for (int e = 0; e < 4; ++e) { p0[4 * g + e] -= ga[g][e]; p1[4 * g + e] -= gb[g][e]; } }
                 if (t == my_nt - 1) {
                     const int lim = 32 * (w & 1) + r32;
 #pragma unroll
@@ -351,46 +372,66 @@
             if (first || __any(rm > THR)) {
                 const float dl = first ? rm : __builtin_fmaxf(rm, 0.f);
                 p0 = p0 - dl; p1 = p1 - dl; cinit = cinit - dl; cref -= dl;
-                if (!first) {
-                    const float f = __builtin_amdgcn_exp2f(-dl); l *= f;
-                    if (hi == 0) wsf[r32] = f;
-                    __builtin_amdgcn_fence(__ATOMIC_RELEASE, "wavefront");
-#pragma unroll
-                    for (int r = 0; r < 16; ++r) { const float fr_ = wsf[crow(r, hi)];
-#pragma unroll
-                        for (int d = 0; d < DV / 32; ++d) o[d][r] *= fr_; }
-                }
+                if (!first) { const float f = __builtin_amdgcn_exp2f(-dl); l *= f; if (hi == 0) wsf[r32] = f; resc = true; }
                 first = false;
             }
             float sacc = 0.f;
 #pragma unroll
             for (int r = 0; r < 16; ++r) { p0[r] = __builtin_amdgcn_exp2f(p0[r]); p1[r] = __builtin_amdgcn_exp2f(p1[r]); sacc += p0[r] + p1[r]; }
             l += sacc;
-            u32x4 pw[4];
+            if (PROBE & 32) { float dmy = 0.f;
+#pragma unroll
+                for (int r = 0; r < 16; ++r) { dmy += __builtin_amdgcn_exp2f(p0[r] - 1.0f) + __builtin_amdgcn_exp2f(p1[r] - 2.0f); }
+                asm volatile("" :: "v"(dmy)); }
 #pragma unroll
             for (int s = 0; s < 2; ++s) {
                 pw[s]     = (u32x4){cvtpk(p0[8 * s], p0[8 * s + 1]), cvtpk(p0[8 * s + 2], p0[8 * s + 3]), cvtpk(p0[8 * s + 4], p0[8 * s + 5]), cvtpk(p0[8 * s + 6], p0[8 * s + 7])};
                 pw[2 + s] = (u32x4){cvtpk(p1[8 * s], p1[8 * s + 1]), cvtpk(p1[8 * s + 2], p1[8 * s + 3]), cvtpk(p1[8 * s + 4], p1[8 * s + 5]), cvtpk(p1[8 * s + 6], p1[8 * s + 7])};
             }
-            LAS const unsigned char* vp = lds + V_OFF + sl * 16384 + ((lane >> 4) & 1) * 32 + (lane & 3) * 8 + (4 * hi + ((lane & 15) >> 2)) * 64;
-#pragma unroll
-            for (int d = 0; d < DV / 32; ++d)
-#pragma unroll
-                for (int s = 0; s < 4; ++s) {
-                    const s16x4 lo = vtr(vp + d * 4096 + s * 1024), hh = vtr(vp + d * 4096 + s * 1024 + 512);
-                    const bf16x8 vf = (bf16x8){lo[0], lo[1], lo[2], lo[3], hh[0], hh[1], hh[2], hh[3]};
-                    o[d] = ATT_MFMA(__builtin_bit_cast(bf16x8, pw[s]), vf, o[d]);
-                }
             if (FOX) {
                 const float gt0 = *(LAS const float*)(lds + G_OFF + sl * 256);
                 done_w = __all((bq - gt0) + cref + 160.0f < 0.f) ? 1u : 0u;
             }
         }
         if (FOX) { if (lane == 0) *(LAS unsigned*)(lds + FLAG_OFF + sl * 32 + w * 4) = done_w; }
-    }
-    ATT_WAIT_BAR0();
+        ATT_WAITV_BAR(tail);
+        if (!tail) ATT_DMA_V(i + 2, sl2);
+        if (act) {
+            if (resc) {
+#pragma unroll
+                for (int r = 0; r < 16; ++r) { const float fr_ = wsf[crow(r, hi)];
+#pragma unroll
+                    for (int d = 0; d < DV / 32; ++d) o[d][r] *= fr_; }
+            }
+            LAS const unsigned char* vp = lds + V_OFF + sl * VSLOT + ((lane >> 4) & 1) * 32 + (lane & 3) * 8 + (4 * hi + ((lane & 15) >> 2)) * 64;
+            s16x4 va[8], vb[8];
+#define ATT_VRD(dst, d) do { _Pragma("unroll") for (int s_ = 0; s_ < 4; ++s_) { dst[2 * s_] = vtr(vp + (d) * 4096 + s_ * 1024); dst[2 * s_ + 1] = vtr(vp + (d) * 4096 + s_ * 1024 + 512); } } while (0)
+#define ATT_PV(src, d) do { _Pragma("unroll") for (int s_ = 0; s_ < 4; ++s_) { const bf16x8 vf_ = (bf16x8){src[2 * s_][0], src[2 * s_][1], src[2 * s_][2], src[2 * s_][3], src[2 * s_ + 1][0], src[2 * s_ + 1][1], src[2 * s_ + 1][2], src[2 * s_ + 1][3]}; \
+                o[d] = ATT_MFMA(__builtin_bit_cast(bf16x8, pw[s_]), vf_, o[d]); } } while (0)
+#define ATT_VPIN(x) asm volatile("" : "+v"(x[0]), "+v"(x[1]), "+v"(x[2]), "+v"(x[3]), "+v"(x[4]), "+v"(x[5]), "+v"(x[6]), "+v"(x[7]))
+            ATT_VRD(va, 0); ATT_VRD(vb, 1); ATT_SBAR();
+            ATT_VPIN(va); ATT_PV(va, 0); ATT_SBAR();
+            if (PROBE & 16) { const bf16x8 z8 = (bf16x8){0,0,0,0,0,0,0,0};
+#pragma unroll
+                for (int k_ = 0; k_ < (DV == 128 ? 16 : 8); ++k_) o[k_ & (DV / 32 - 1)] = ATT_MFMA(z8, __builtin_bit_cast(bf16x8, pw[k_ & 3]), o[k_ & (DV / 32 - 1)]); ATT_SBAR(); }
+            if (DV == 128) { ATT_VRD(va, 2); ATT_SBAR(); ATT_VPIN(vb); ATT_PV(vb, 1); ATT_SBAR(); ATT_VRD(vb, 3); ATT_SBAR(); ATT_VPIN(va); ATT_PV(va, 2); ATT_SBAR(); ATT_VPIN(vb); ATT_PV(vb, 3); ATT_SBAR(); }
+            else { ATT_VPIN(vb); ATT_PV(vb, 1); ATT_SBAR(); }
+#undef ATT_VPIN
+#undef ATT_VRD
+#undef ATT_PV
+        }
+        ATT_WAITV_BAR(tail);
+        sl = (sl == 2) ? 0 : sl + 1; sl2 = (sl2 == 2) ? 0 : sl2 + 1;
+    }
+    asm volatile("s_waitcnt vmcnt(0)" ::: "memory");
+    if (w < 4) ATT_BAR();
+    ATT_BAR();
     l_out = halfsum(l);
-#undef ATT_DMA
+#undef ATT_TILE
+#undef ATT_DMA_K
+#undef ATT_DMA_V
+#undef ATT_BAR
+#undef ATT_WAITV_BAR
 }
 
 __device__ __forceinline__ void row_recip(LAS float* wsf, float l, int r32, int hi, float (&rli)[16]) {
@@ -422,7 +463,7 @@
 __device__ __forceinline__ const bf16_t* slot_ptr(const bf16_t* P, int s) { return P + (size_t)s * SEQ * 64; }
 
 __device__ __forceinline__ void fox_unit(LAS unsigned char* lds, const bf16_t* P, const float* G, const unsigned* kmax, bf16_t* MIXED, int h, int qb) {
-    const int tid = threadIdx.x, lane = tid & 63, r32 = lane & 31, hi = lane >> 5; const int w = __builtin_amdgcn_readfirstlane(tid >> 6);
+    int tid_ = threadIdx.x; asm volatile("" : "+v"(tid_)); const int tid = tid_, lane = tid & 63, r32 = lane & 31, hi = lane >> 5; const int w = __builtin_amdgcn_readfirstlane(tid >> 6);
     f32x16 o[2]; float l;
     attn_pass<64, true>(lds, slot_ptr(P, h), slot_ptr(P, 8 + h), slot_ptr(P, 16 + h), nullptr, G + (size_t)h * SEQ, kmax + 2 * h, qb, o, l);
     LAS float* wsf = (LAS float*)(lds + WSF_OFF) + w * 64; float rli[16];
@@ -433,13 +474,190 @@
     stage_gate_store((LAS float*)(lds + OST_OFF + w * 8192), o[0], o[1], lane, r32, hi, slot_ptr(P, 24 + h) + (size_t)row0 * 64, MIXED + (size_t)row0 * DM + h * 64);
 }
 
+#undef LAS
+}
+
+namespace attp {
+#define LAS __attribute__((address_space(3)))
+using att::bf16_t; using att::bf16x8; using att::s16x4; using att::f32x16; using att::u32x4; using att::crow; using att::cvtpk; using att::glds16; using att::vtr;
+constexpr int KSLOT = att::KSLOT, VSLOT = att::VSLOT, WSF_OFF = att::WSF_OFF;
+constexpr int K_OFF = 0, V_OFF = 4 * KSLOT;
+static_assert(V_OFF + 3 * VSLOT <= att::WSF_OFF, "rings must stay below the per-wave scratch words");
+constexpr float THRL = 8.0f;
+#define PSBAR() __builtin_amdgcn_sched_barrier(0)
+#define PPIN(x) asm volatile("" : "+v"(x))
+#define PMFMA(a, b, c) __builtin_amdgcn_mfma_f32_32x32x16_bf16(a, b, c, 0, 0, 0)
+#define PWAIT_BAR(N) asm volatile("s_waitcnt vmcnt(" #N ") lgkmcnt(0)\n\ts_barrier" ::: "memory")
+#define PMX3(a, b, c) __builtin_fmaxf(__builtin_fmaxf((a), (b)), (c))
+typedef LAS const unsigned char* lds_cptr;
+__device__ __forceinline__ void kload2(bf16x8* kf, lds_cptr kp, int j) { kf[2 * j] = *(LAS const bf16x8*)(kp + j * 2048); kf[2 * j + 1] = *(LAS const bf16x8*)(kp + j * 2048 + 512); }
+
+__device__ __forceinline__ void diff_pass(LAS unsigned char* lds, const bf16_t* __restrict__ Qh, const bf16_t* __restrict__ Kh, const bf16_t* __restrict__ Va, const bf16_t* __restrict__ Vb,
+                                          int qb, f32x16 (&o)[4], float& l_out) {
+    int tid_ = threadIdx.x; asm volatile("" : "+v"(tid_)); const int tid = tid_, lane = tid & 63, r32 = lane & 31, hi = lane >> 5; const int wid = __builtin_amdgcn_readfirstlane(tid >> 6);
+    const int q0 = qb * 256, NT = 4 * qb + 4;
+    const int limw = NT - 4 + (wid >> 1);
+    const unsigned lds0 = (unsigned)(uintptr_t)lds;
+    LAS float* wsf = (LAS float*)(lds + WSF_OFF) + wid * 64;
+    const unsigned kvo = (unsigned)(lane * 128 + wid * 16);
+    const unsigned vvo = (unsigned)((16 * (wid & 3) + (lane >> 2)) * 128 + (wid >> 2) * 64 + (lane & 3) * 16);
+    const unsigned kdst = lds0 + K_OFF + wid * 1024, vdstA = lds0 + V_OFF + wid * 1024, vdstB = lds0 + V_OFF + (wid + 8) * 1024;
+#define DMA_K(t, slotk) att::glds16s((const char*)Kh + (size_t)(t) * 8192, kvo, (unsigned)__builtin_amdgcn_readfirstlane(kdst + (slotk)))
+#define DMA_V(t, slotv) do { att::glds16s((const char*)Va + (size_t)(t) * 8192, vvo, (unsigned)__builtin_amdgcn_readfirstlane(vdstA + (slotv))); att::glds16s((const char*)Vb + (size_t)(t) * 8192, vvo, (unsigned)__builtin_amdgcn_readfirstlane(vdstB + (slotv))); } while (0)
+    const lds_cptr kp0 = lds + K_OFF + hi * 1024 + r32 * 16;
+    const lds_cptr vp0 = lds + V_OFF + ((lane >> 4) & 1) * 32 + (lane & 3) * 8 + (4 * hi + ((lane & 15) >> 2)) * 64;
+    DMA_K(0, 0); DMA_V(0, 0); DMA_K(1, KSLOT);
+    bf16x8 qr[4];
+    { const bf16_t* Qw = Qh + (size_t)(q0 + 32 * wid + r32) * 64 + hi * 8;
+#pragma unroll
+      for (int d0 = 0; d0 < 4; ++d0) qr[d0] = *(const bf16x8*)(Qw + d0 * 16); }
+    float mhat = 0.f, l_reg = 0.f;
+#pragma unroll
+    for (int d = 0; d < 4; ++d)
+#pragma unroll
+        for (int r = 0; r < 16; ++r) o[d][r] = 0.f;
+    f32x16 negm;
+#pragma unroll
+    for (int r = 0; r < 16; ++r) negm[r] = 0.f;
+    PPIN(negm);
+    bool resc = false;
+    bf16x8 kw0, kw1, kw2, kw3; s16x4 wl0, wl1, wl2, wl3, wh0, wh1, wh2, wh3; u32x4 pa0, pa1, pa2, pa3, pb0, pb1, pb2, pb3;
+    int ks_cur = 0, ks_next = KSLOT, ks_free = 3 * KSLOT, vs_prev = 0, vs_cur = 0, vs_next = VSLOT;
+#define ROT() do { ks_free = (ks_free == 3 * KSLOT) ? 0 : ks_free + KSLOT; ks_cur = ks_next; ks_next = (ks_next == 3 * KSLOT) ? 0 : ks_next + KSLOT; vs_prev = vs_cur; vs_cur = vs_next; vs_next = (vs_next == 2 * VSLOT) ? 0 : vs_next + VSLOT; } while (0)
+#define KFO(f) (((f) >> 1) * 2048 + ((f) & 1) * 512)
+#define KLD(i, f, slot) do { kw##i = *(LAS const bf16x8*)(kp0 + (slot) + KFO(f)); } while (0)
+#define KFIRST(slot) do { KLD(0, 0, slot); KLD(1, 1, slot); KLD(2, 2, slot); KLD(3, 3, slot); } while (0)
+#define PKW(P, i) cvtpk(P[i], P[i + 1])
+    asm volatile("" : "+v"(qr[0]), "+v"(qr[1]), "+v"(qr[2]), "+v"(qr[3]));
+    DMA_K(2, 2 * KSLOT);
+    PWAIT_BAR(4);
+    {
+        bf16x8 kf[8]; f32x16 c0, c1;
+#pragma unroll
+        for (int d0 = 0; d0 < 4; ++d0) kload2(kf, kp0, d0);
+        c0 = PMFMA(kf[0], qr[0], negm); c1 = PMFMA(kf[1], qr[0], negm);
+#pragma unroll
+        for (int d0 = 1; d0 < 4; ++d0) { c0 = PMFMA(kf[2 * d0], qr[d0], c0); c1 = PMFMA(kf[2 * d0 + 1], qr[d0], c1); }
+        const float rm = att::rowmax32(c0, c1); mhat = rm; float sacc = 0.f;
+#pragma unroll
+        for (int r = 0; r < 16; ++r) { c0[r] = __builtin_amdgcn_exp2f(c0[r] - rm); c1[r] = __builtin_amdgcn_exp2f(c1[r] - rm); sacc += c0[r] + c1[r]; negm[r] = -rm; }
+        PPIN(negm); l_reg = sacc;
+        pa0 = (u32x4){PKW(c0, 0), PKW(c0, 2), PKW(c0, 4), PKW(c0, 6)}; pa1 = (u32x4){PKW(c0, 8), PKW(c0, 10), PKW(c0, 12), PKW(c0, 14)};
+        pa2 = (u32x4){PKW(c1, 0), PKW(c1, 2), PKW(c1, 4), PKW(c1, 6)}; pa3 = (u32x4){PKW(c1, 8), PKW(c1, 10), PKW(c1, 12), PKW(c1, 14)};
+    }
+    PWAIT_BAR(0);
+    DMA_K(3, 3 * KSLOT); DMA_V(1, VSLOT); ROT();
+    KFIRST(ks_cur);
+    PWAIT_BAR(3);
+#define PAF(x) __builtin_bit_cast(bf16x8, x)
+#define WFR(i) (bf16x8){wl##i[0], wl##i[1], wl##i[2], wl##i[3], wh##i[0], wh##i[1], wh##i[2], wh##i[3]}
+#define VOFF(j) (((j) & 3) * 4096 + ((j) >> 2) * 1024)
+#define VRDL(i, j) do { wl##i = vtr(vp_ + VOFF(j)); } while (0)
+#define VRDH(i, j) do { wh##i = vtr(vp_ + VOFF(j) + 512); } while (0)
+#define EX(v) __builtin_amdgcn_exp2f(v)
+#define GAPA(MF, R0, R1) do { MF; R0; R1; PSBAR(); } while (0)
+#define GAPB(MF, X, i, PWN, k, R0, R1) do { MF; X[i] = EX(X[i]); X[i + 1] = EX(X[i + 1]); sacc += X[i]; sacc += X[i + 1]; PWN[k] = cvtpk(X[i], X[i + 1]); PPIN(sacc); PPIN(PWN); R0; R1; PSBAR(); } while (0)
+#define KR1(G, i) do { if (G) { KLD(i, i, ks_next); } } while (0)
+#define NOP_ do { } while (0)
+#define STEP(PC0, PC1, PC2, PC3, PN0, PN1, PN2, PN3, t, MASK, GK, GV, GL) do { PSBAR(); \
+    const lds_cptr vp_ = vp0 + vs_prev; f32x16 C0, C1; \
+    GAPA(C0 = PMFMA(kw0, qr[0], negm), KLD(0, 4, ks_cur), VRDL(0, 0)); \
+    GAPA(C1 = PMFMA(kw1, qr[0], negm), KLD(1, 5, ks_cur), VRDH(0, 0)); \
+    GAPA(C0 = PMFMA(kw2, qr[1], C0),   KLD(2, 6, ks_cur), VRDL(1, 1)); \
+    GAPA(C1 = PMFMA(kw3, qr[1], C1),   KLD(3, 7, ks_cur), VRDH(1, 1)); \
+    GAPA(C0 = PMFMA(kw0, qr[2], C0),   VRDL(2, 2), NOP_); \
+    GAPA(C1 = PMFMA(kw1, qr[2], C1),   VRDH(2, 2), NOP_); \
+    GAPA(C0 = PMFMA(kw2, qr[3], C0),   VRDL(3, 3), NOP_); \
+    GAPA(C1 = PMFMA(kw3, qr[3], C1),   VRDH(3, 3), NOP_); \
+    if (GK) { DMA_K((t) + 3, ks_free); } if (GV) { DMA_V((t) + 1, vs_next); } \
+    if (MASK) { if ((t) > limw) { _Pragma("unroll") for (int r = 0; r < 16; ++r) { C0[r] = -INFINITY; C1[r] = -INFINITY; } } } \
+    { float a = PMX3(C0[0], C0[1], C1[0]), b = PMX3(C0[2], C0[3], C1[1]); a = PMX3(a, C1[2], C1[3]); \
+      _Pragma("unroll") for (int r = 4; r < 16; r += 4) { a = PMX3(a, C0[r], C0[r + 1]); b = PMX3(b, C0[r + 2], C0[r + 3]); a = PMX3(a, C1[r], C1[r + 1]); b = PMX3(b, C1[r + 2], C1[r + 3]); } \
+      float rm = __builtin_fmaxf(a, b); { auto rr = __builtin_amdgcn_permlane32_swap(__float_as_uint(rm), __float_as_uint(rm), false, false); rm = __builtin_fmaxf(__uint_as_float(rr[0]), __uint_as_float(rr[1])); } \
+      resc = false; \
+      if (__builtin_expect(__any(rm > THRL), 0)) { const float dl = __builtin_fmaxf(rm, 0.f); mhat += dl; \
+        _Pragma("unroll") for (int r = 0; r < 16; ++r) { C0[r] -= dl; C1[r] -= dl; } \
+        _Pragma("unroll") for (int r = 0; r < 16; ++r) negm[r] = -mhat; PPIN(negm); \
+        const float f = __builtin_amdgcn_exp2f(-dl); l_reg *= f; if (hi == 0) wsf[r32] = f; resc = true; } } \
+    float sacc = 0.f; PSBAR(); \
+    GAPB(o[0] = PMFMA(PAF(PC0), WFR(0), o[0]), C0, 0,  PN0, 0, VRDL(0, 4),  VRDH(0, 4)); \
+    GAPB(o[1] = PMFMA(PAF(PC0), WFR(1), o[1]), C0, 2,  PN0, 1, VRDL(1, 5),  VRDH(1, 5)); \
+    GAPB(o[2] = PMFMA(PAF(PC0), WFR(2), o[2]), C0, 4,  PN0, 2, VRDL(2, 6),  VRDH(2, 6)); \
+    GAPB(o[3] = PMFMA(PAF(PC0), WFR(3), o[3]), C0, 6,  PN0, 3, VRDL(3, 7),  VRDH(3, 7)); \
+    GAPB(o[0] = PMFMA(PAF(PC1), WFR(0), o[0]), C0, 8,  PN1, 0, VRDL(0, 8),  VRDH(0, 8)); \
+    GAPB(o[1] = PMFMA(PAF(PC1), WFR(1), o[1]), C0, 10, PN1, 1, VRDL(1, 9),  VRDH(1, 9)); \
+    GAPB(o[2] = PMFMA(PAF(PC1), WFR(2), o[2]), C0, 12, PN1, 2, VRDL(2, 10), VRDH(2, 10)); \
+    GAPB(o[3] = PMFMA(PAF(PC1), WFR(3), o[3]), C0, 14, PN1, 3, VRDL(3, 11), VRDH(3, 11)); \
+    GAPB(o[0] = PMFMA(PAF(PC2), WFR(0), o[0]), C1, 0,  PN2, 0, VRDL(0, 12), VRDH(0, 12)); \
+    GAPB(o[1] = PMFMA(PAF(PC2), WFR(1), o[1]), C1, 2,  PN2, 1, VRDL(1, 13), VRDH(1, 13)); \
+    GAPB(o[2] = PMFMA(PAF(PC2), WFR(2), o[2]), C1, 4,  PN2, 2, VRDL(2, 14), VRDH(2, 14)); \
+    GAPB(o[3] = PMFMA(PAF(PC2), WFR(3), o[3]), C1, 6,  PN2, 3, VRDL(3, 15), VRDH(3, 15)); \
+    GAPB(o[0] = PMFMA(PAF(PC3), WFR(0), o[0]), C1, 8,  PN3, 0, KR1(GL, 0), NOP_); \
+    GAPB(o[1] = PMFMA(PAF(PC3), WFR(1), o[1]), C1, 10, PN3, 1, KR1(GL, 1), NOP_); \
+    GAPB(o[2] = PMFMA(PAF(PC3), WFR(2), o[2]), C1, 12, PN3, 2, KR1(GL, 2), NOP_); \
+    GAPB(o[3] = PMFMA(PAF(PC3), WFR(3), o[3]), C1, 14, PN3, 3, KR1(GL, 3), NOP_); \
+    l_reg += sacc; \
+    } while (0)
+#define STEP_ODD(t, MASK, GK, GV, GL)  STEP(pa0, pa1, pa2, pa3, pb0, pb1, pb2, pb3, t, MASK, GK, GV, GL)
+#define STEP_EVEN(t, MASK, GK, GV, GL) STEP(pb0, pb1, pb2, pb3, pa0, pa1, pa2, pa3, t, MASK, GK, GV, GL)
+#define RESC() do { if (resc) { _Pragma("unroll") for (int r = 0; r < 16; ++r) { const float f_ = wsf[crow(r, hi)]; o[0][r] *= f_; o[1][r] *= f_; o[2][r] *= f_; o[3][r] *= f_; } } } while (0)
+    int t = 1;
+    for (; t + 5 < NT; t += 2) {
+        STEP_ODD(t, false, true, true, true);      PWAIT_BAR(3); RESC(); ROT();
+        STEP_EVEN(t + 1, false, true, true, true); PWAIT_BAR(3); RESC(); ROT();
+    }
+#define ENDW(tt) do { if ((tt) + 3 < NT) { PWAIT_BAR(3); } else if ((tt) + 2 < NT) { PWAIT_BAR(2); } else { PWAIT_BAR(0); } } while (0)
+    for (; t + 1 < NT; t += 2) {
+        STEP_ODD(t, true, (t + 3 < NT), (t + 1 < NT), (t + 1 < NT));          ENDW(t);     RESC(); ROT();
+        STEP_EVEN(t + 1, true, (t + 4 < NT), (t + 2 < NT), (t + 2 < NT));     ENDW(t + 1); RESC(); ROT();
+    }
+    STEP_ODD(NT - 1, true, false, false, false); RESC();
+    { const lds_cptr vp_ = vp0 + vs_cur;
+#pragma unroll
+      for (int d = 0; d < 4; ++d) {
+          s16x4 lo[4], hh[4];
+#pragma unroll
+          for (int s = 0; s < 4; ++s) { lo[s] = vtr(vp_ + d * 4096 + s * 1024); hh[s] = vtr(vp_ + d * 4096 + s * 1024 + 512); }
+#define DPK(k) (bf16x8){lo[k][0], lo[k][1], lo[k][2], lo[k][3], hh[k][0], hh[k][1], hh[k][2], hh[k][3]}
+          o[d] = PMFMA(PAF(pb0), DPK(0), o[d]); o[d] = PMFMA(PAF(pb1), DPK(1), o[d]); o[d] = PMFMA(PAF(pb2), DPK(2), o[d]); o[d] = PMFMA(PAF(pb3), DPK(3), o[d]);
+#undef DPK
+      } }
+    asm volatile("s_waitcnt vmcnt(0) lgkmcnt(0)\n\ts_barrier" ::: "memory");
+    l_out = att::halfsum(l_reg);
+#undef DMA_K
+#undef DMA_V
+#undef ROT
+#undef PKW
+#undef PAF
+#undef WFR
+#undef VOFF
+#undef VRDL
+#undef VRDH
+#undef EX
+#undef GAPA
+#undef GAPB
+#undef KR1
+#undef KFO
+#undef KLD
+#undef KFIRST
+#undef NOP_
+#undef STEP
+#undef STEP_ODD
+#undef STEP_EVEN
+#undef RESC
+#undef ENDW
+}
+#undef LAS
+}
+namespace att {
+#define LAS __attribute__((address_space(3)))
 constexpr size_t OBUF_MAP_FLOATS = (size_t)4 * 64 * 8 * 64 * 64;
 __device__ __forceinline__ void diff_unit(LAS unsigned char* lds, volatile LAS int* misc, const bf16_t* P, bf16_t* MIXED, float* obuf, unsigned* tick, float lam, const float* __restrict__ subln_g, int mp, int qb) {
-    const int tid = threadIdx.x, lane = tid & 63, r32 = lane & 31, hi = lane >> 5; const int w = __builtin_amdgcn_readfirstlane(tid >> 6);
+    int tid_ = threadIdx.x; asm volatile("" : "+v"(tid_)); const int tid = tid_, lane = tid & 63, r32 = lane & 31, hi = lane >> 5; const int w = __builtin_amdgcn_readfirstlane(tid >> 6);
     const int hd = mp >> 1, m = mp & 1;
     LAS float* wsf = (LAS float*)(lds + WSF_OFF) + w * 64; float rli[16];
     f32x16 o[4]; float l;
-    attn_pass<128, false>(lds, slot_ptr(P, 32 + mp), slot_ptr(P, 40 + mp), slot_ptr(P, 48 + 2 * hd), slot_ptr(P, 49 + 2 * hd), nullptr, nullptr, qb, o, l);
+    attp::diff_pass(lds, slot_ptr(P, 32 + mp), slot_ptr(P, 40 + mp), slot_ptr(P, 48 + 2 * hd), slot_ptr(P, 49 + 2 * hd), qb, o, l);
     row_recip(wsf, l, r32, hi, rli);
     const size_t rec = (((size_t)(hd * 64 + qb) * 8 + w) * 64 + lane) * 64;
     f32x4* mine = (f32x4*)(obuf + (size_t)m * OBUF_MAP_FLOATS + rec);
@@ -457,7 +675,7 @@
     if (tid == 0) { __builtin_amdgcn_fence(__ATOMIC_RELEASE, "agent"); asm volatile("s_waitcnt vmcnt(0)" ::: "memory");
                     misc[1] = (int)__hip_atomic_fetch_add(tick + hd * 64 + qb, 1u, __ATOMIC_RELAXED, __HIP_MEMORY_SCOPE_AGENT); }
     __syncthreads();
-    if (misc[1] == 0) return;
+    if ((misc[1] & 1) == 0) return;
     if (tid == 0) { __builtin_amdgcn_fence(__ATOMIC_ACQUIRE, "agent"); asm volatile("s_waitcnt vmcnt(0)" ::: "memory"); }
     __syncthreads();
     const float ca = (m == 0) ? 1.0f : -lam, cb = (m == 0) ? -lam : 1.0f;
@@ -572,7 +790,7 @@
 constexpr size_t WS_PROJ = 48 * MiB;
 constexpr size_t WS_STASH = 176 * MiB;
 constexpr size_t WS_END = 240 * MiB;
-constexpr int CW_QUEUE = 0, CW_KMAX = 64, CW_TICK = 128, CW_BAR = 4096;
+constexpr int CW_QUEUE = 0, CW_KMAX = 512, CW_TICK = 576, CW_BAR = 4096;
 #ifndef USE_CG_SYNC
 #define USE_CG_SYNC 0
 #endif
@@ -655,6 +873,10 @@
 #define GRID_SYNC(k) do { if (IN(k) && IN((k) + 1)) xcd_barrier(bar); } while (0)
 #endif
 
+#ifndef PROBE
+#define PROBE 0
+#endif
+    for (int rep_ = 0; rep_ < ((PROBE & 1) ? 2 : 1); ++rep_) {
     if (IN(0)) {
         const int gw = bx * NWAVES + wave, NGW = G * NWAVES;
         LAS float* scr = (LAS float*)(lds + wave * 16384);
@@ -727,17 +949,22 @@
         pg8::gemm_phase<pg8::EpiProj, pg8::StaticOrder, true, true>(lds, g, S, E);
     }
     GRID_SYNC(1);
+    }
 
     if (IN(2)) {
-        const float lam = __expf(wave_sum(lq1[lane] * lk1[lane])) - __expf(wave_sum(lq2[lane] * lk2[lane])) + 0.2f;
+        float lam;
+        { int l_ = threadIdx.x & 63; asm volatile("" : "+v"(l_));
+          const float lv = __expf(wave_sum(lq1[l_] * lk1[l_])) - __expf(wave_sum(lq2[l_] * lk2[l_])) + 0.2f;
+          lam = __uint_as_float(__builtin_amdgcn_readfirstlane(__float_as_uint(lv))); }
         for (;;) {
-            if (tid == 0) MISC[0] = (int)atomicAdd(ctl + CW_QUEUE, 1u);
+            if (threadIdx.x == 0) MISC[0] = (int)atomicAdd(ctl + CW_QUEUE, 1u);
             __syncthreads();
             const int idx = MISC[0];
             __syncthreads();
             if (idx >= 1024) break;
-            if (idx < 512) att::diff_unit(lds, MISC, PROJ, MIXED, STASH, ctl + CW_TICK, lam, subln_g, idx & 7, 63 - (idx >> 3));
-            else att::fox_unit(lds, PROJ, GC, ctl + CW_KMAX, MIXED, (idx - 512) & 7, 63 - ((idx - 512) >> 3));
+            if (idx < 256) att::diff_unit(lds, MISC, PROJ, MIXED, STASH, ctl + CW_TICK, lam, subln_g, idx & 7, 63 - (idx >> 3));
+            else if (idx < 768) att::fox_unit(lds, PROJ, GC, ctl + CW_KMAX, MIXED, (idx - 256) & 7, 63 - ((idx - 256) >> 3));
+            else att::diff_unit(lds, MISC, PROJ, MIXED, STASH, ctl + CW_TICK, lam, subln_g, (idx - 768) & 7, 31 - ((idx - 768) >> 3));
         }
     }
     GRID_SYNC(2);
@@ -782,6 +1009,10 @@
     for (int i = 0; i < 11; ++i) a.in[i] = (const float*)d_in[i];
     a.out = (float*)d_out; a.ws = (unsigned char*)d_ws;
 #if MK_N_LAUNCHES == 1
+#if PROBE == 64
+    a.ph_lo = 0; a.ph_hi = 2; hipLaunchKernelGGL(hymba_fwd, dim3(grid), dim3(NWAVES * 64), LDS_BYTES, stream, a);
+    (void)hipMemsetAsync((char*)d_ws + WS_CTL, 0, CTL_ZERO_BYTES, stream);
+#endif
     a.ph_lo = 0; a.ph_hi = 5;
     void* kargs[] = {&a};
 #if USE_CG_SYNC
@@ -790,6 +1021,10 @@
 #else
     (void)kargs; hipLaunchKernelGGL(hymba_fwd, dim3(grid), dim3(NWAVES * 64), LDS_BYTES, stream, a);
 #endif
+#if PROBE == 128
+    (void)hipMemsetAsync((char*)d_ws + WS_CTL, 0, CTL_ZERO_BYTES, stream);
+    a.ph_lo = 3; a.ph_hi = 5; hipLaunchKernelGGL(hymba_fwd, dim3(grid), dim3(NWAVES * 64), LDS_BYTES, stream, a);
+#endif
 #else
     for (int ph = 0; ph < 5; ++ph) { a.ph_lo = ph; a.ph_hi = ph + 1; hipLaunchKernelGGL(hymba_fwd, dim3(grid), dim3(NWAVES * 64), LDS_BYTES, stream, a); }
 #endif
```
